# Kernel tuning notes

Measured on AMD Instinct MI355X. Metric: run time of the kernel, lower is better.

The kernel has to match this reference:

```python
"""Hybrid streaming encoder trunk: one inference step for two request groups that share weights.

Per layer (DEPTH layers):
  h = RMSNorm(x) * (1 + scale1(c)) + shift1(c)
  z = h @ w_in + b_in, one combined projection whose columns are split between the mLSTM branch,
      the HGRN2 branch and the two per-channel merge gates
  mLSTM branch (8 heads x 256): causal depthwise conv (width 4) + SiLU on q/k columns, exponential
      input gate, sigmoid forget gate, running-max stabiliser, chunkwise-parallel matrix memory,
      per-head RMSNorm, sigmoid output gate, projection to D_MODEL
  HGRN2 branch (16 heads, key/forget dim 128, value dim 128): forget gate with layer-wise lower bound,
      key = 1 - forget, chunkwise gated linear recurrence, per-head RMSNorm, sigmoid output gate,
      projection to D_MODEL
  merged = sigmoid(gA) * branchA + sigmoid(gB) * branchB ; x += gate1(c) * (merged @ w_o)
  h = RMSNorm(x) * (1 + scale2(c)) + shift2(c) ; x += gate2(c) * (relu(h @ w_up)^2 @ w_down)
Final RMSNorm.

All recurrences are exact per-frame causal recurrences; chunks of CHUNK frames are only a blocking
device, so a frame reads itself and earlier frames (which is within the chunk-causal reach).

Inputs:
  x_prompt (BATCH, SEQ, D_MODEL)          first SEQ frames of BATCH new streams (positions 0..SEQ-1)
  x_sample (DEC_BATCH, DEC_SEQ, D_MODEL)  next frames of DEC_BATCH running streams (positions PAST_LEN..)
  cache_conv    (DEPTH, DEC_BATCH, CONV_W-1, 2*MA_WIDTH)   last pre-conv mLSTM q/k rows
  state_mlstm_C (DEPTH, DEC_BATCH, MA_HEADS, MA_HEAD_DIM, MA_HEAD_DIM)  stabilised matrix memory
  state_mlstm_n (DEPTH, DEC_BATCH, MA_HEADS, MA_HEAD_DIM)  stabilised normaliser
  state_mlstm_m (DEPTH, DEC_BATCH, MA_HEADS)               running-max stabiliser
  state_hgrn    (DEPTH, DEC_BATCH, HB_HEADS, HB_KEY_DIM, HB_VAL_DIM)  HGRN2 expanded state
  c_prompt (BATCH, D_MODEL), c_sample (DEC_BATCH, D_MODEL)  conditioning vectors
  weights with leading DEPTH axis (final_g is (D_MODEL,))
Returns the tuple
  (y_prompt (BATCH, SEQ, D_MODEL), y_sample (DEC_BATCH, DEC_SEQ, D_MODEL),
   conv_p (DEPTH, BATCH, CONV_W-1, 2*MA_WIDTH), C_p (DEPTH, BATCH, MA_HEADS, MA_HEAD_DIM, MA_HEAD_DIM),
   n_p (DEPTH, BATCH, MA_HEADS, MA_HEAD_DIM), m_p (DEPTH, BATCH, MA_HEADS),
   S_p (DEPTH, BATCH, HB_HEADS, HB_KEY_DIM, HB_VAL_DIM),
   conv_s, C_s, n_s, m_s, S_s  (same layouts with DEC_BATCH))
"""
import jax, jax.numpy as jnp
from jax import lax
import numpy as np

D_MODEL = 2048
BATCH = 4
SEQ = 4096
DEPTH = 4
DEC_BATCH = 8
DEC_SEQ = 16

CHUNK = 64
MA_HEADS = 8
MA_HEAD_DIM = 256
MA_WIDTH = MA_HEADS * MA_HEAD_DIM
CONV_W = 4
HB_HEADS = 16
HB_KEY_DIM = 128
HB_VAL_DIM = 128
HB_WIDTH = HB_HEADS * HB_KEY_DIM
HB_VWIDTH = HB_HEADS * HB_VAL_DIM
D_FF = 4 * D_MODEL
N_IN = 4 * MA_WIDTH + 2 * HB_WIDTH + 2 * HB_VWIDTH + 2 * D_MODEL + 2 * MA_HEADS
EPS = 1e-6
NEG = -1e30


def rmsnorm(x, g):
    xf = x.astype(jnp.float32)
    y = xf * lax.rsqrt(jnp.mean(xf * xf, axis=-1, keepdims=True) + EPS)
    return (y * g.astype(jnp.float32)).astype(x.dtype)


def head_rmsnorm(h, g):
    y = h * lax.rsqrt(jnp.mean(h * h, axis=-1, keepdims=True) + EPS)
    return y.reshape(h.shape[:2] + (-1,)) * g.astype(jnp.float32)


def to_chunks(a, L):
    B, T = a.shape[:2]
    return jnp.swapaxes(a.reshape((B, T // L, L) + a.shape[2:]), 0, 1)


def from_chunks(a):
    a = jnp.swapaxes(a, 0, 1)
    return a.reshape((a.shape[0], a.shape[1] * a.shape[2]) + a.shape[3:])


def causal_dwconv(buf, u, w, b):
    full = jnp.concatenate([buf.astype(jnp.float32), u], axis=1)
    T = u.shape[1]
    wf = w.astype(jnp.float32)
    y = b.astype(jnp.float32) + full[:, 0:T] * wf[0]
    for j in range(1, CONV_W):
        y = y + full[:, j:j + T] * wf[j]
    return y, full[:, -(CONV_W - 1):]


def mlstm_step(carry, inp):
    c_mat, n_vec, m_run = carry
    q, k, v, ig, lf = inp
    L = q.shape[1]
    mask = jnp.tril(jnp.ones((L, L), dtype=bool))
    b = jnp.swapaxes(jnp.cumsum(lf, axis=1), 1, 2)
    igt = jnp.swapaxes(ig, 1, 2)
    log_d = jnp.where(mask, b[..., :, None] - b[..., None, :] + igt[..., None, :], NEG)
    log_inter = b + m_run[..., None]
    m_t = jnp.maximum(log_inter, jnp.max(log_d, axis=-1))
    d = jnp.exp(log_d - m_t[..., None])
    w_inter = jnp.exp(log_inter - m_t)
    s = jnp.einsum('blhd,bshd->bhls', q, k) * d
    num = (jnp.einsum('bhls,bshv->blhv', s, v)
           + jnp.swapaxes(w_inter, 1, 2)[..., None] * jnp.einsum('blhd,bhdv->blhv', q, c_mat))
    qn = jnp.sum(s, axis=-1) + w_inter * jnp.einsum('blhd,bhd->bhl', q, n_vec)
    denom = jnp.maximum(jnp.abs(qn), jnp.exp(-m_t))
    h = num / jnp.swapaxes(denom, 1, 2)[..., None]
    w_last = jnp.swapaxes(d[..., -1, :], 1, 2)[..., None]
    decay = w_inter[..., -1]
    c_new = decay[..., None, None] * c_mat + jnp.einsum('bshd,bshv->bhdv', k * w_last, v)
    n_new = decay[..., None] * n_vec + jnp.sum(k * w_last, axis=1)
    return (c_new, n_new, m_t[..., -1]), h


def mlstm_scan(q, k, v, ig, lf, c0, n0, m0):
    L = min(CHUNK, q.shape[1])
    xs = (to_chunks(q, L), to_chunks(k, L), to_chunks(v, L), to_chunks(ig, L), to_chunks(lf, L))
    init = (c0.astype(jnp.float32), n0.astype(jnp.float32), m0.astype(jnp.float32))
    (c1, n1, m1), h = lax.scan(mlstm_step, init, xs)
    return from_chunks(h), c1, n1, m1


def hgrn_step(s_mat, inp):
    q, k, v, lf = inp
    L = q.shape[1]
    mask = jnp.tril(jnp.ones((L, L), dtype=bool))[:, :, None, None]
    b = jnp.cumsum(lf, axis=1)
    decay = jnp.exp(jnp.where(mask, b[:, :, None] - b[:, None, :], NEG))
    a = jnp.einsum('btshd,bshd->bhts', decay * q[:, :, None], k)
    o = jnp.einsum('bhts,bshv->bthv', a, v) + jnp.einsum('bthd,bhdv->bthv', q * jnp.exp(b), s_mat)
    b_last = b[:, -1]
    s_new = (jnp.exp(b_last)[..., None] * s_mat
             + jnp.einsum('bshd,bshv->bhdv', k * jnp.exp(b_last[:, None] - b), v))
    return s_new, o


def hgrn_scan(q, k, v, lf, s0):
    L = min(CHUNK, q.shape[1])
    xs = (to_chunks(q, L), to_chunks(k, L), to_chunks(v, L), to_chunks(lf, L))
    s1, o = lax.scan(hgrn_step, s0.astype(jnp.float32), xs)
    return from_chunks(o), s1


def mixer_block(h, conv_buf, c0, n0, m0, s0, lb, w_in, b_in, conv_w, conv_b,
                ma_norm, hb_norm, w_br_a, w_br_b, w_o):
    B, T, _ = h.shape
    dt = h.dtype
    z = (h @ w_in + b_in).astype(jnp.float32)
    cuts = [int(i) for i in np.cumsum([2 * MA_WIDTH, MA_WIDTH, MA_WIDTH, HB_WIDTH, HB_WIDTH,
                                      HB_VWIDTH, HB_VWIDTH, D_MODEL, D_MODEL, MA_HEADS])]
    qk_a, v_a, o_a, q_b, f_b, i_b, og_b, g_a, g_b, ig_a, fg_a = jnp.split(z, cuts, axis=-1)
    qk_a, new_buf = causal_dwconv(conv_buf, qk_a, conv_w, conv_b)
    q_a, k_a = jnp.split(jax.nn.silu(qk_a), 2, axis=-1)
    q_a = q_a.reshape(B, T, MA_HEADS, MA_HEAD_DIM)
    k_a = k_a.reshape(B, T, MA_HEADS, MA_HEAD_DIM) * (MA_HEAD_DIM ** -0.5)
    v_a = v_a.reshape(B, T, MA_HEADS, MA_HEAD_DIM)
    h_a, c1, n1, m1 = mlstm_scan(q_a, k_a, v_a, ig_a, jax.nn.log_sigmoid(fg_a), c0, n0, m0)
    y_a = head_rmsnorm(h_a, ma_norm) * jax.nn.sigmoid(o_a)
    lb = lb.astype(jnp.float32)
    f_gate = lb + (1.0 - lb) * jax.nn.sigmoid(f_b)
    log_f = jnp.log(f_gate)
    k_b = (1.0 - lb) * jax.nn.sigmoid(-f_b)
    q_b = jax.nn.silu(q_b)
    hshape = (B, T, HB_HEADS, HB_KEY_DIM)
    h_b, s1 = hgrn_scan(q_b.reshape(hshape), k_b.reshape(hshape),
                        i_b.reshape(B, T, HB_HEADS, HB_VAL_DIM), log_f.reshape(hshape), s0)
    y_b = head_rmsnorm(h_b, hb_norm) * jax.nn.sigmoid(og_b)
    merged = (jax.nn.sigmoid(g_a) * (y_a.astype(dt) @ w_br_a)
              + jax.nn.sigmoid(g_b) * (y_b.astype(dt) @ w_br_b))
    out = merged.astype(dt) @ w_o
    return out, new_buf, c1, n1, m1, s1


def trunk(x, c, conv_c, st_c, st_n, st_m, st_s, lb_all, ada_w, ada_b, norm1_g, norm2_g,
          w_in, b_in, conv_w, conv_b, ma_norm, hb_norm, w_br_a, w_br_b, w_o, w_up, w_down, final_g):
    cs = jax.nn.silu(c)
    bufs, cms, nvs, mrs, sms = [], [], [], [], []
    for l in range(DEPTH):
        mod = (cs @ ada_w[l] + ada_b[l])[:, None, :]
        sh1, sc1, g1, sh2, sc2, g2 = jnp.split(mod, 6, axis=-1)
        h = rmsnorm(x, norm1_g[l]) * (1 + sc1) + sh1
        out, buf, c1, n1, m1, s1 = mixer_block(h, conv_c[l], st_c[l], st_n[l], st_m[l], st_s[l], lb_all[l],
                                               w_in[l], b_in[l], conv_w[l], conv_b[l], ma_norm[l], hb_norm[l],
                                               w_br_a[l], w_br_b[l], w_o[l])
        x = x + (g1 * out).astype(x.dtype)
        h = rmsnorm(x, norm2_g[l]) * (1 + sc2) + sh2
        u = jnp.square(jax.nn.relu(h @ w_up[l]))
        x = x + (g2 * (u @ w_down[l])).astype(x.dtype)
        bufs.append(buf); cms.append(c1); nvs.append(n1); mrs.append(m1); sms.append(s1)
    y = rmsnorm(x, final_g)
    return y, jnp.stack(bufs), jnp.stack(cms), jnp.stack(nvs), jnp.stack(mrs), jnp.stack(sms)


def setup_inputs(seed: int = 0) -> dict:
    key = jax.random.key(seed)
    ks = jax.random.split(key, 32)
    f32 = jnp.float32

    def nrm(k, shape, s):
        return jax.random.normal(k, shape, f32) * s

    D = D_MODEL
    b_in = nrm(ks[13], (DEPTH, N_IN), 0.02)
    fg_off = jax.random.uniform(ks[14], (DEPTH, MA_HEADS), f32, minval=3.0, maxval=6.0)
    b_in = b_in.at[:, N_IN - MA_HEADS:].add(fg_off)
    return {
        'x_prompt': nrm(ks[0], (BATCH, SEQ, D), 1.0),
        'x_sample': nrm(ks[1], (DEC_BATCH, DEC_SEQ, D), 1.0),
        'cache_conv': nrm(ks[2], (DEPTH, DEC_BATCH, CONV_W - 1, 2 * MA_WIDTH), 1.0),
        'state_mlstm_C': nrm(ks[3], (DEPTH, DEC_BATCH, MA_HEADS, MA_HEAD_DIM, MA_HEAD_DIM), 0.1),
        'state_mlstm_n': nrm(ks[4], (DEPTH, DEC_BATCH, MA_HEADS, MA_HEAD_DIM), 0.1),
        'state_mlstm_m': nrm(ks[5], (DEPTH, DEC_BATCH, MA_HEADS), 1.0),
        'state_hgrn': nrm(ks[6], (DEPTH, DEC_BATCH, HB_HEADS, HB_KEY_DIM, HB_VAL_DIM), 0.3),
        'c_prompt': nrm(ks[7], (BATCH, D), 1.0),
        'c_sample': nrm(ks[8], (DEC_BATCH, D), 1.0),
        'ada_w': nrm(ks[9], (DEPTH, D, 6 * D), 0.5 * D ** -0.5),
        'ada_b': nrm(ks[10], (DEPTH, 6 * D), 0.02),
        'norm1_g': 1.0 + nrm(ks[11], (DEPTH, D), 0.02),
        'norm2_g': 1.0 + nrm(ks[12], (DEPTH, D), 0.02),
        'w_in': nrm(ks[15], (DEPTH, D, N_IN), D ** -0.5),
        'b_in': b_in,
        'conv_w': nrm(ks[16], (DEPTH, CONV_W, 2 * MA_WIDTH), 0.5),
        'conv_b': nrm(ks[17], (DEPTH, 2 * MA_WIDTH), 0.02),
        'ma_norm': 1.0 + nrm(ks[18], (DEPTH, MA_WIDTH), 0.02),
        'hgrn_lb_raw': nrm(ks[19], (DEPTH, HB_WIDTH), 1.0),
        'hb_norm': 1.0 + nrm(ks[20], (DEPTH, HB_VWIDTH), 0.02),
        'w_br_a': nrm(ks[21], (DEPTH, MA_WIDTH, D), MA_WIDTH ** -0.5),
        'w_br_b': nrm(ks[22], (DEPTH, HB_VWIDTH, D), HB_VWIDTH ** -0.5),
        'w_o': nrm(ks[23], (DEPTH, D, D), D ** -0.5),
        'w_up': nrm(ks[24], (DEPTH, D, D_FF), D ** -0.5),
        'w_down': nrm(ks[25], (DEPTH, D_FF, D), D_FF ** -0.5),
        'final_g': 1.0 + nrm(ks[26], (D,), 0.02),
    }


def reference(x_prompt, x_sample, cache_conv, state_mlstm_C, state_mlstm_n, state_mlstm_m, state_hgrn,
              c_prompt, c_sample, ada_w, ada_b, norm1_g, norm2_g, w_in, b_in, conv_w, conv_b, ma_norm,
              hgrn_lb_raw, hb_norm, w_br_a, w_br_b, w_o, w_up, w_down, final_g):
    lb_sm = jax.nn.softmax(hgrn_lb_raw.astype(jnp.float32), axis=0)
    lb_all = jnp.cumsum(lb_sm, axis=0) - lb_sm[0]
    weights = (ada_w, ada_b, norm1_g, norm2_g, w_in, b_in, conv_w, conv_b, ma_norm, hb_norm,
               w_br_a, w_br_b, w_o, w_up, w_down, final_g)
    bp = x_prompt.shape[0]
    f32 = jnp.float32
    z_conv = jnp.zeros((DEPTH, bp, CONV_W - 1, 2 * MA_WIDTH), f32)
    z_c = jnp.zeros((DEPTH, bp, MA_HEADS, MA_HEAD_DIM, MA_HEAD_DIM), f32)
    z_n = jnp.zeros((DEPTH, bp, MA_HEADS, MA_HEAD_DIM), f32)
    z_m = jnp.zeros((DEPTH, bp, MA_HEADS), f32)
    z_s = jnp.zeros((DEPTH, bp, HB_HEADS, HB_KEY_DIM, HB_VAL_DIM), f32)
    y_prompt, conv_p, c_p, n_p, m_p, s_p = trunk(x_prompt, c_prompt, z_conv, z_c, z_n, z_m, z_s,
                                                 lb_all, *weights)
    y_sample, conv_s, c_s, n_s, m_s, s_s = trunk(x_sample, c_sample, cache_conv, state_mlstm_C,
                                                 state_mlstm_n, state_mlstm_m, state_hgrn,
                                                 lb_all, *weights)
    return (y_prompt, y_sample, conv_p, c_p, n_p, m_p, s_p, conv_s, c_s, n_s, m_s, s_s)
```

## Files before the change

### kernel.hip

```cpp
#include <hip/hip_runtime.h>
#include <cstdio>
#include <cstdint>
#ifndef MK_PER_PHASE
#define MK_PER_PHASE 0
#endif
namespace pg8 {
#define PG8_LAS __attribute__((address_space(3)))
typedef unsigned short bf16_t;
typedef short bf16x8 __attribute__((ext_vector_type(8)));
typedef float f32x4 __attribute__((ext_vector_type(4)));
typedef unsigned u32x4 __attribute__((ext_vector_type(4)));
constexpr int BM = 256, BK = 64, HALF = 128, HTB = HALF * BK * 2  , STAGE_BYTES = 8 * HTB, NXCD = 8, WGM = 8;

__host__ __device__ __forceinline__ int lds_byte(int r, int c) { const int st = (r >> 4) * 2 + (c >> 5), rr = r & 15, cc = c & 31, ob = rr * 64 + cc * 2; return st * 1024 + (ob ^ (((ob >> 9) & 1) << 5)); }
__host__ __device__ __forceinline__ void stage_rc(int b, int& R, int& C) { const int st = b / 1024, sb = b % 1024, swz = sb ^ (((sb >> 9) & 1) << 5); R = (st >> 1) * 16 + swz / 64; C = (st & 1) * 32 + (swz % 64) / 2; }
__host__ __device__ __forceinline__ int perm32(int rho) { const int n = rho >> 4, i = rho & 15; return 8 * (i >> 2) + 4 * n + (i & 3); }

struct Unit { int pm, pn; };
struct Gemm { const bf16_t* A; const bf16_t* Bt; int M, N, K; };

struct StaticOrder {
    int nM, nN, nwg, G, c;
    __host__ __device__ void init(int M, int N, int G_, int c_) { nM = M / BM; nN = N / BM; nwg = nM * nN; G = G_; c = c_; }
    __host__ __device__ bool next(int i, Unit& u) const {
        const long L = (long)i * G + c; if (L >= nwg) return false;
        int wgid = (int)L; { const int q = nwg / NXCD, r = nwg % NXCD, xcd = wgid % NXCD, off = wgid / NXCD; wgid = (xcd < r ? xcd * (q + 1) : r * (q + 1) + (xcd - r) * q) + off; }
        const int nig = WGM * nN, gid = wgid / nig, fm = gid * WGM, gsz = (nM - fm) < WGM ? (nM - fm) : WGM;
        u.pm = fm + ((wgid % nig) % gsz); u.pn = (wgid % nig) / gsz; return true;
    }
    __device__ __forceinline__ void a_ready(const Unit&) const {}
    __device__ __forceinline__ void done(const Unit&) const {}
};

__device__ __forceinline__ unsigned cvt_pk_bf16(float lo, float hi) { unsigned r; asm volatile("v_cvt_pk_bf16_f32 %0, %1, %2" : "=v"(r) : "v"(lo), "v"(hi)); return r; }
typedef float f32x2 __attribute__((ext_vector_type(2)));
template <class Epi, class Sched, bool ALIGN_EPI = false, bool SP2 = false>
__device__ __forceinline__ void gemm_phase(PG8_LAS unsigned char* lds, const Gemm g, const Sched& S, const Epi& E) {
    int tid_ = threadIdx.x; asm volatile("" : "+v"(tid_));
    const int tid = tid_, wid = __builtin_amdgcn_readfirstlane(tid >> 6), lane = tid & 63, wr = wid >> 2, wc = wid & 3, fr = lane & 15, fq = lane >> 4;
    const int K = g.K, nt = K / BK;
    unsigned voffA[2], voffB[2];
#pragma unroll
    for (int i = 0; i < 2; ++i) { int R, C; stage_rc(tid * 16 + i * 8192, R, C); const int Rb = Epi::PERM ? ((R & ~31) + perm32(R & 31)) : R;
        voffA[i] = (unsigned)(R * K + C) * 2u; voffB[i] = (unsigned)(Rb * K + C) * 2u; }
    const size_t kstep = (size_t)(BK * 2);
    const size_t hstep = (size_t)HALF * K * 2;
    const size_t tstep = 2 * hstep;
    const unsigned ldsw = (unsigned)wid * 1024u;
    const int aoff = lds_byte(wr * 64 + fr, fq * 8), boff = lds_byte(wc * 32 + fr, fq * 8);
#define PG8_SA(b, h) (((b) * 2 + (h)) * HTB)
#define PG8_SB(b, h) ((4 + (b) * 2 + (h)) * HTB)
#define PG8_STAGE(bufoff, gbase, voff) do { _Pragma("unroll") for (int _i = 0; _i < 2; ++_i) \
        __builtin_amdgcn_global_load_lds((const unsigned*)((const char*)(gbase) + (voff)[_i]), (PG8_LAS unsigned*)(lds + (bufoff) + ldsw + _i * 8192), 16, 0, 0); } while (0)
#define PG8_LDA(dst, b, h) do { _Pragma("unroll") for (int m = 0; m < 4; ++m) _Pragma("unroll") for (int k = 0; k < 2; ++k) dst[m][k] = *(const PG8_LAS bf16x8*)(lds + PG8_SA(b, h) + aoff + m * 2048 + k * 1024); } while (0)
#define PG8_LDB(dst, b, h) do { _Pragma("unroll") for (int n = 0; n < 2; ++n) _Pragma("unroll") for (int k = 0; k < 2; ++k) dst[n][k] = *(const PG8_LAS bf16x8*)(lds + PG8_SB(b, h) + boff + n * 2048 + k * 1024); } while (0)
#define PG8_MMA(ai, bj, At, Bt) do { __builtin_amdgcn_s_setprio(1); _Pragma("unroll") for (int m = 0; m < 4; ++m) _Pragma("unroll") for (int n = 0; n < 2; ++n) _Pragma("unroll") for (int k = 0; k < 2; ++k) \
        acc[ai][bj][m][n] = __builtin_amdgcn_mfma_f32_16x16x32_bf16(Bt[n][k], At[m][k], acc[ai][bj][m][n], 0, 0, 0); __builtin_amdgcn_s_setprio(0); } while (0)
#define PG8_WAIT_V(n) asm volatile("s_waitcnt vmcnt(" #n ")" ::: "memory")
#define PG8_WAIT_L(n) asm volatile("s_waitcnt lgkmcnt(" #n ")" ::: "memory")
#define PG8_BAR __builtin_amdgcn_s_barrier()
#define PG8_SCHED __builtin_amdgcn_sched_barrier(0)
    Unit cur, nxt; int ui = 0;
    if (!S.next(0, cur)) return;
    f32x4 acc[2][2][4][2];
#pragma unroll
    for (int a = 0; a < 2; ++a)
#pragma unroll
        for (int b = 0; b < 2; ++b)
#pragma unroll
            for (int m = 0; m < 4; ++m)
#pragma unroll
                for (int n = 0; n < 2; ++n) acc[a][b][m][n] = (f32x4){0.f, 0.f, 0.f, 0.f};
    bf16x8 At[4][2], B0[2][2], B1[2][2];
    const char* cA = (const char*)g.A + (size_t)cur.pm * tstep; const char* cB = (const char*)g.Bt + (size_t)cur.pn * tstep;
    S.a_ready(cur);
    if constexpr (SP2) {
        PG8_STAGE(PG8_SB(0, 0), cB, voffB); PG8_STAGE(PG8_SB(0, 1), cB + hstep, voffB); PG8_STAGE(PG8_SA(0, 0), cA, voffA); PG8_STAGE(PG8_SA(0, 1), cA + hstep, voffA);
        if (wr == 1) PG8_BAR;
        PG8_WAIT_V(2); PG8_BAR;
        PG8_STAGE(PG8_SB(1, 0), cB + kstep, voffB); PG8_STAGE(PG8_SA(1, 0), cA + kstep, voffA); PG8_STAGE(PG8_SB(1, 1), cB + hstep + kstep, voffB);
        PG8_WAIT_V(6); PG8_BAR;
    } else {
        PG8_STAGE(PG8_SB(0, 0), cB, voffB); PG8_STAGE(PG8_SA(0, 0), cA, voffA); PG8_STAGE(PG8_SB(0, 1), cB + hstep, voffB); PG8_STAGE(PG8_SA(0, 1), cA + hstep, voffA);
        if (wr == 1) PG8_BAR;
        PG8_WAIT_V(4); PG8_BAR;
        PG8_STAGE(PG8_SB(1, 0), cB + kstep, voffB); PG8_STAGE(PG8_SA(1, 0), cA + kstep, voffA); PG8_STAGE(PG8_SB(1, 1), cB + hstep + kstep, voffB);
        PG8_WAIT_V(6); PG8_BAR;
    }
    for (;;) {
        const bool has_next = S.next(ui + 1, nxt);
        const char* nA = has_next ? (const char*)g.A + (size_t)nxt.pm * tstep : cA; const char* nB = has_next ? (const char*)g.Bt + (size_t)nxt.pn * tstep : cB;
        for (int t = 0; t < nt; t += 2) {
            const bool last = (t == nt - 2);
            const char* a1 = cA + (size_t)(t + 1) * kstep;
            const char* a2 = last ? nA : cA + (size_t)(t + 2) * kstep; const char* b2 = last ? nB : cB + (size_t)(t + 2) * kstep;
            const char* a3 = a2 + kstep; const char* b3 = b2 + kstep;
            if (last && has_next) S.a_ready(nxt);
            if constexpr (SP2) {
            PG8_LDB(B0, 0, 0); PG8_LDB(B1, 0, 1); PG8_SCHED; PG8_LDA(At, 0, 0); PG8_STAGE(PG8_SA(1, 1), a1 + hstep, voffA);
            PG8_WAIT_V(8); PG8_WAIT_L(0); PG8_BAR; PG8_MMA(0, 0, At, B0); PG8_MMA(0, 1, At, B1); PG8_BAR; PG8_SCHED;
            PG8_LDA(At, 0, 1); PG8_STAGE(PG8_SB(0, 0), b2, voffB); PG8_STAGE(PG8_SB(0, 1), b2 + hstep, voffB); PG8_STAGE(PG8_SA(0, 0), a2, voffA);
            PG8_WAIT_V(8); PG8_WAIT_L(0); PG8_BAR; PG8_MMA(1, 0, At, B0); PG8_MMA(1, 1, At, B1); PG8_BAR; PG8_SCHED;
            PG8_LDB(B0, 1, 0); PG8_LDB(B1, 1, 1); PG8_SCHED; PG8_LDA(At, 1, 0); PG8_STAGE(PG8_SA(0, 1), a2 + hstep, voffA);
            PG8_WAIT_V(8); PG8_WAIT_L(0); PG8_BAR; PG8_MMA(0, 0, At, B0); PG8_MMA(0, 1, At, B1); PG8_BAR; PG8_SCHED;
            PG8_LDA(At, 1, 1); PG8_STAGE(PG8_SB(1, 0), b3, voffB); PG8_STAGE(PG8_SB(1, 1), b3 + hstep, voffB); PG8_STAGE(PG8_SA(1, 0), a3, voffA);
            PG8_WAIT_V(8); PG8_WAIT_L(0); PG8_BAR; PG8_MMA(1, 0, At, B0); PG8_MMA(1, 1, At, B1); PG8_BAR; PG8_SCHED;
            } else {
            PG8_LDB(B0, 0, 0); PG8_SCHED; PG8_LDA(At, 0, 0); PG8_STAGE(PG8_SA(1, 1), a1 + hstep, voffA);
            PG8_WAIT_L(8); PG8_BAR; PG8_WAIT_L(0); PG8_MMA(0, 0, At, B0); PG8_BAR; PG8_SCHED;
            PG8_LDB(B1, 0, 1); PG8_STAGE(PG8_SB(0, 0), b2, voffB);
            PG8_BAR; PG8_WAIT_L(0); PG8_MMA(0, 1, At, B1); PG8_BAR;
            PG8_LDA(At, 0, 1); PG8_STAGE(PG8_SA(0, 0), a2, voffA);
            PG8_BAR; PG8_WAIT_L(0); PG8_MMA(1, 0, At, B0); PG8_BAR; PG8_SCHED;
            PG8_STAGE(PG8_SB(0, 1), b2 + hstep, voffB);
            PG8_WAIT_V(6); PG8_BAR; PG8_MMA(1, 1, At, B1); PG8_BAR;
            PG8_LDB(B0, 1, 0); PG8_SCHED; PG8_LDA(At, 1, 0); PG8_STAGE(PG8_SA(0, 1), a2 + hstep, voffA);
            PG8_WAIT_L(8); PG8_BAR; PG8_WAIT_L(0); PG8_MMA(0, 0, At, B0); PG8_BAR; PG8_SCHED;
            PG8_LDB(B1, 1, 1); PG8_STAGE(PG8_SB(1, 0), b3, voffB);
            PG8_BAR; PG8_WAIT_L(0); PG8_MMA(0, 1, At, B1); PG8_BAR;
            PG8_LDA(At, 1, 1); PG8_STAGE(PG8_SA(1, 0), a3, voffA);
            PG8_BAR; PG8_WAIT_L(0); PG8_MMA(1, 0, At, B0); PG8_BAR; PG8_SCHED;
            PG8_STAGE(PG8_SB(1, 1), b3 + hstep, voffB);
            PG8_WAIT_V(6); PG8_BAR; PG8_MMA(1, 1, At, B1); PG8_BAR;
            }
        }
        if constexpr (ALIGN_EPI) { if (wr == 0) PG8_BAR; }
        if constexpr (!Epi::AFTER_DRAIN) { E(acc, cur, wr, wc, fr, fq); S.done(cur); }
        if (!has_next) break;
#pragma unroll
        for (int a = 0; a < 2; ++a)
#pragma unroll
            for (int b = 0; b < 2; ++b)
#pragma unroll
                for (int m = 0; m < 4; ++m)
#pragma unroll
                    for (int n = 0; n < 2; ++n) acc[a][b][m][n] = (f32x4){0.f, 0.f, 0.f, 0.f};
        cur = nxt; cA = nA; cB = nB; ++ui;
        if constexpr (ALIGN_EPI) { if (wr == 1) PG8_BAR; }
    }
    PG8_WAIT_V(0);
    if constexpr (!ALIGN_EPI) { if (wr == 0) PG8_BAR; }
    PG8_BAR;
    if constexpr (Epi::AFTER_DRAIN) { E.fused(acc, cur, wr, wc, fr, fq, lds, wid, lane); S.done(cur); }
#undef PG8_SA
#undef PG8_SB
#undef PG8_STAGE
#undef PG8_LDA
#undef PG8_LDB
#undef PG8_MMA
#undef PG8_WAIT_V
#undef PG8_WAIT_L
#undef PG8_BAR
#undef PG8_SCHED
}
}

constexpr int D = 2048, NB = 4, SEQ = 4096, DEPTH = 4, NSB = 8, SSEQ = 16;
constexpr int MPR = NB * SEQ;
constexpr int MS = NSB * SSEQ;
constexpr int M = MPR + MS;
constexpr int MP = 16640;
constexpr int NIN = 20496, NINP = 20736;
constexpr int DFF = 8192;
constexpr int ZQK = 0, ZVA = 4096, ZOA = 6144, ZQB = 8192, ZFB = 10240, ZIB = 12288, ZOGB = 14336, ZGA = 16384, ZGB = 18432, ZGT = 20480;
constexpr int MODW = 6 * D;
constexpr float EPS = 1e-6f;
constexpr int NCHUNKS = NB * (SEQ / 64) + NSB;

__device__ __forceinline__ int row_batch(int r) { int b = r < MPR ? (r >> 12) : 4 + ((r - MPR) >> 4); return b > 11 ? 11 : b; }
__device__ __forceinline__ float bf2f(unsigned short b) { return __uint_as_float(((unsigned)b) << 16); }
__device__ __forceinline__ float sigm(float x) { return 1.0f / (1.0f + __expf(-x)); }

namespace pg8 {
__device__ __forceinline__ void unpack8(const u32x4 w, float (&f)[8]) {
    f[0] = __uint_as_float(w.x << 16); f[1] = __uint_as_float(w.x & 0xffff0000u); f[2] = __uint_as_float(w.y << 16); f[3] = __uint_as_float(w.y & 0xffff0000u);
    f[4] = __uint_as_float(w.z << 16); f[5] = __uint_as_float(w.z & 0xffff0000u); f[6] = __uint_as_float(w.w << 16); f[7] = __uint_as_float(w.w & 0xffff0000u);
}
struct EpiZ {
    static constexpr bool PERM = true, AFTER_DRAIN = false;
    bf16_t* Z; const float* bias; float* G;
    __device__ __forceinline__ void operator()(const f32x4 (&acc)[2][2][4][2], const Unit& u, int wr, int wc, int fr, int fq) const {
        const int row0 = u.pm * BM + wr * 64 + fr, col0 = u.pn * BM + wc * 32 + 8 * fq;
        f32x4 bv[2][2];
#pragma unroll
        for (int bj = 0; bj < 2; ++bj)
#pragma unroll
            for (int n = 0; n < 2; ++n) bv[bj][n] = *(const f32x4*)(bias + col0 + bj * HALF + 4 * n);
        const bool gates = (u.pn == 80) && (wc == 0) && (fq < 2);
#pragma unroll
        for (int ai = 0; ai < 2; ++ai)
#pragma unroll
            for (int m = 0; m < 4; ++m) { const int row = row0 + ai * HALF + m * 16; bf16_t* rowp = Z + (size_t)row * NINP + col0;
#pragma unroll
                for (int bj = 0; bj < 2; ++bj) { const f32x4 v0 = acc[ai][bj][m][0] + bv[bj][0], v1 = acc[ai][bj][m][1] + bv[bj][1];
                    u32x4 w; w.x = cvt_pk_bf16(v0[0], v0[1]); w.y = cvt_pk_bf16(v0[2], v0[3]); w.z = cvt_pk_bf16(v1[0], v1[1]); w.w = cvt_pk_bf16(v1[2], v1[3]);
                    *(u32x4*)(rowp + bj * HALF) = w;
                    if (bj == 0 && gates) { float* gp = G + (size_t)row * 16 + 8 * fq; *(f32x4*)gp = v0; *(f32x4*)(gp + 4) = v1; } } }
    }
};
struct EpiGateTmp {
    static constexpr bool PERM = true, AFTER_DRAIN = false;
    const bf16_t* Zg; float* T;
    __device__ __forceinline__ void operator()(const f32x4 (&acc)[2][2][4][2], const Unit& u, int wr, int wc, int fr, int fq) const {
        const int row0 = u.pm * BM + wr * 64 + fr, col0 = u.pn * BM + wc * 32 + 8 * fq;
#pragma unroll
        for (int ai = 0; ai < 2; ++ai)
#pragma unroll
            for (int m = 0; m < 4; ++m) { const int row = row0 + ai * HALF + m * 16;
#pragma unroll
                for (int bj = 0; bj < 2; ++bj) { const int c = col0 + bj * HALF; float gz[8]; unpack8(*(const u32x4*)(Zg + (size_t)row * NINP + c), gz);
                    f32x4 v0 = acc[ai][bj][m][0], v1 = acc[ai][bj][m][1];
#pragma unroll
                    for (int j = 0; j < 4; ++j) { v0[j] *= sigm(gz[j]); v1[j] *= sigm(gz[4 + j]); }
                    float* tp = T + (size_t)row * D + c; *(f32x4*)tp = v0; *(f32x4*)(tp + 4) = v1; } }
    }
};
struct EpiMerge {
    static constexpr bool PERM = true, AFTER_DRAIN = false;
    const bf16_t* Zg; const float* T; bf16_t* O;
    __device__ __forceinline__ void operator()(const f32x4 (&acc)[2][2][4][2], const Unit& u, int wr, int wc, int fr, int fq) const {
        const int row0 = u.pm * BM + wr * 64 + fr, col0 = u.pn * BM + wc * 32 + 8 * fq;
#pragma unroll
        for (int ai = 0; ai < 2; ++ai)
#pragma unroll
            for (int m = 0; m < 4; ++m) { const int row = row0 + ai * HALF + m * 16;
#pragma unroll
                for (int bj = 0; bj < 2; ++bj) { const int c = col0 + bj * HALF; float gz[8]; unpack8(*(const u32x4*)(Zg + (size_t)row * NINP + c), gz);
                    const float* tp = T + (size_t)row * D + c; f32x4 v0 = *(const f32x4*)tp, v1 = *(const f32x4*)(tp + 4);
#pragma unroll
                    for (int j = 0; j < 4; ++j) { v0[j] += acc[ai][bj][m][0][j] * sigm(gz[j]); v1[j] += acc[ai][bj][m][1][j] * sigm(gz[4 + j]); }
                    u32x4 w; w.x = cvt_pk_bf16(v0[0], v0[1]); w.y = cvt_pk_bf16(v0[2], v0[3]); w.z = cvt_pk_bf16(v1[0], v1[1]); w.w = cvt_pk_bf16(v1[2], v1[3]);
                    *(u32x4*)(O + (size_t)row * D + c) = w; } }
    }
};
struct EpiResid {
    static constexpr bool PERM = false, AFTER_DRAIN = false;
    float* X; const float* gate;
    __device__ __forceinline__ void operator()(const f32x4 (&acc)[2][2][4][2], const Unit& u, int wr, int wc, int fr, int fq) const {
        const int row0 = u.pm * BM + wr * 64 + fr, col0 = u.pn * BM + wc * 32 + 4 * fq;
#pragma unroll
        for (int ai = 0; ai < 2; ++ai)
#pragma unroll
            for (int m = 0; m < 4; ++m) { const int row = row0 + ai * HALF + m * 16; const float* gp = gate + (size_t)row_batch(row) * MODW + col0; float* xp = X + (size_t)row * D + col0;
#pragma unroll
                for (int bj = 0; bj < 2; ++bj)
#pragma unroll
                    for (int n = 0; n < 2; ++n) { const int o = bj * HALF + n * 16; const f32x4 gv = *(const f32x4*)(gp + o), xv = *(const f32x4*)(xp + o); *(f32x4*)(xp + o) = xv + gv * acc[ai][bj][m][n]; }
                asm volatile("" ::: "memory"); }
    }
};
struct EpiRelu2 {
    static constexpr bool PERM = true, AFTER_DRAIN = false;
    bf16_t* O; int ldc;
    __device__ __forceinline__ void operator()(const f32x4 (&acc)[2][2][4][2], const Unit& u, int wr, int wc, int fr, int fq) const {
        const int row0 = u.pm * BM + wr * 64 + fr, col0 = u.pn * BM + wc * 32 + 8 * fq;
#pragma unroll
        for (int ai = 0; ai < 2; ++ai)
#pragma unroll
            for (int m = 0; m < 4; ++m) { bf16_t* rowp = O + (size_t)(row0 + ai * HALF + m * 16) * ldc + col0;
#pragma unroll
                for (int bj = 0; bj < 2; ++bj) { f32x4 v0 = acc[ai][bj][m][0], v1 = acc[ai][bj][m][1];
#pragma unroll
                    for (int j = 0; j < 4; ++j) { const float a = fmaxf(v0[j], 0.f), b = fmaxf(v1[j], 0.f); v0[j] = a * a; v1[j] = b * b; }
                    u32x4 w; w.x = cvt_pk_bf16(v0[0], v0[1]); w.y = cvt_pk_bf16(v0[2], v0[3]); w.z = cvt_pk_bf16(v1[0], v1[1]); w.w = cvt_pk_bf16(v1[2], v1[3]);
                    *(u32x4*)(rowp + bj * HALF) = w; } }
    }
};
}

constexpr size_t MiB = 1u << 20;
constexpr size_t WS_CTL = 0, CTL_ZERO_BYTES = 1 * MiB;
constexpr size_t WS_MOD = 1 * MiB;
constexpr size_t WS_LB = 4 * MiB;
constexpr size_t WS_BIN = 4 * MiB + 65536;
constexpr size_t WS_E1 = 5 * MiB, WS_E2 = 8 * MiB;
constexpr size_t WS_G = 11 * MiB;
constexpr size_t WS_W = 16 * MiB;
constexpr size_t W_WIN = 0, W_WBA = 81 * MiB, W_WBB = 89 * MiB, W_WO = 97 * MiB, W_WUP = 105 * MiB, W_WDN = 137 * MiB, W_LAYER = 169 * MiB;
constexpr size_t WS_X = 692 * MiB;
constexpr size_t WS_H = 822 * MiB;
constexpr size_t WS_Z = 887 * MiB;
constexpr size_t WS_QA = 1546 * MiB;
constexpr size_t WS_KA = 1611 * MiB;
constexpr size_t WS_QB = 1676 * MiB;
constexpr size_t WS_KB = 1741 * MiB;
constexpr size_t WS_HA = 1806 * MiB;
constexpr size_t WS_HB = 1936 * MiB;
constexpr size_t WS_END = 2066 * MiB;
static_assert((size_t)NINP * D * 2 <= 81 * MiB && (size_t)MP * NINP * 2 <= (WS_QA - WS_Z) && (size_t)MP * D * 2 == 65 * MiB && WS_W + 4 * W_LAYER <= WS_X, "ws map");
constexpr int CW_BAR = 4096;

constexpr size_t O_YP = 0, O_YS = O_YP + (size_t)MPR * D, O_CONVP = O_YS + (size_t)MS * D, O_CP = O_CONVP + (size_t)DEPTH * NB * 3 * 4096,
    O_NP = O_CP + (size_t)DEPTH * NB * 8 * 65536, O_MP = O_NP + (size_t)DEPTH * NB * 8 * 256, O_SP = O_MP + (size_t)DEPTH * NB * 8,
    O_CONVS = O_SP + (size_t)DEPTH * NB * 16 * 16384, O_CS = O_CONVS + (size_t)DEPTH * NSB * 3 * 4096, O_NS = O_CS + (size_t)DEPTH * NSB * 8 * 65536,
    O_MS = O_NS + (size_t)DEPTH * NSB * 8 * 256, O_SS = O_MS + (size_t)DEPTH * NSB * 8, O_END = O_SS + (size_t)DEPTH * NSB * 16 * 16384;

constexpr int RING_OFF = 0, RING_BYTES = 131072;
constexpr int LDS_BYTES = 155648;
constexpr int MISC_OFF = LDS_BYTES - 256;
constexpr int SC_Q = 0, SC_K = 33792, SC_VT = 67584, SC_VW = 79104, SC_CT = 90624, SC_P = 132864, SC_H = 142080, SC_END = 151296;
constexpr int LQB = 528;
constexpr int LVB = 144;
constexpr int HS_Q = 0, HS_K = 17408, HS_VT = 34816, HS_ST = 44032, HS_P = 61440, HS_H = 70656;
constexpr int LHB = 272;
static_assert(SC_END <= MISC_OFF, "LDS map");

#define GAS __attribute__((address_space(1)))
#define LAS __attribute__((address_space(3)))
#define DI __device__ __forceinline__
typedef unsigned short bf16;
typedef float f32x4 __attribute__((ext_vector_type(4)));
typedef unsigned u32x2 __attribute__((ext_vector_type(2)));
typedef unsigned u32x4 __attribute__((ext_vector_type(4)));
typedef short bf16x8 __attribute__((ext_vector_type(8)));
typedef GAS unsigned gu32;
#define RLX_AGENT __ATOMIC_RELAXED, __HIP_MEMORY_SCOPE_AGENT
#define LDS_WAIT() asm volatile("s_waitcnt lgkmcnt(0)" ::: "memory")
#define VM_WAIT() asm volatile("s_waitcnt vmcnt(0)" ::: "memory")
DI unsigned f2bf(float f) { unsigned u = __float_as_uint(f); return (u + 0x7fffu + ((u >> 16) & 1u)) >> 16; }
DI unsigned pk2(float lo, float hi) { return f2bf(lo) | (f2bf(hi) << 16); }
DI float wave_sum(float v) {
#pragma unroll
    for (int o = 1; o < 64; o <<= 1) v += __shfl_xor(v, o);
    return v;
}
DI float logsig(float x) { return fminf(x, 0.f) - __logf(1.0f + __expf(-fabsf(x))); }
#define XB_TMO      128
#define XB_XCNT(j)  (256  + 64 * (j))
#define XB_XSUB(j)  (1280 + 64 * (j))
#define XB_XGEN(j)  (2304 + 64 * (j))
#define XB_TOP      3328
#define XB_TOPGEN   3392
#define XCD_BAR_WORDS 3456
#define XB_SPIN_CAP (1u << 18)

__device__ __forceinline__ unsigned xb_ld(unsigned* p)              { return __hip_atomic_load(p, __ATOMIC_RELAXED, __HIP_MEMORY_SCOPE_AGENT); }
__device__ __forceinline__ unsigned xb_add(unsigned* p, unsigned v) { return __hip_atomic_fetch_add(p, v, __ATOMIC_RELAXED, __HIP_MEMORY_SCOPE_AGENT); }
__device__ __forceinline__ unsigned xb_xcc_id() { return (unsigned)__builtin_amdgcn_s_getreg((3 << 11) | 20) & 0xFu; }
#define XB_SPIN(cond, bar) do { unsigned _sp = 0; while (cond) { __builtin_amdgcn_s_sleep(1); \
    if ((++_sp & 255u) == 0u) { if (xb_ld(&(bar)[XB_TMO])) break; if (_sp > XB_SPIN_CAP) { atomicAdd(&(bar)[XB_TMO], 1u); break; } } } } while (0)

struct XcdBarrier {
    unsigned* bar; unsigned x;
    volatile LAS unsigned* st;
};

__device__ __forceinline__ XcdBarrier xcd_barrier_post(unsigned* bar, volatile LAS unsigned* st) {
    XcdBarrier b; b.bar = bar; b.x = xb_xcc_id(); b.st = st;
    if (threadIdx.x == 0) (void)xb_add(&bar[XB_XCNT(b.x)], 1u);
    return b;
}
__device__ __forceinline__ void xcd_barrier_complete(unsigned* bar, unsigned x, unsigned& nloc, unsigned& nx) {
    const unsigned G = gridDim.x * gridDim.y * gridDim.z;
    unsigned sum, cnt, mine, sp = 0u;
    for (;;) {
        sum = 0u; cnt = 0u; mine = 0u;
#pragma unroll
        for (unsigned j = 0; j < 16; ++j) { const unsigned c = xb_ld(&bar[XB_XCNT(j)]); sum += c; cnt += (c > 0u) ? 1u : 0u; mine = (j == x) ? c : mine; }
        if (sum == G) break;
        __builtin_amdgcn_s_sleep(1);
        if ((++sp & 255u) == 0u) { if (xb_ld(&bar[XB_TMO])) break; if (sp > XB_SPIN_CAP) { atomicAdd(&bar[XB_TMO], 1u); break; } }
    }
    nloc = mine > 0u ? mine : 1u; nx = cnt > 0u ? cnt : 1u;
}

__device__ __forceinline__ void xcd_barrier(const XcdBarrier& b) {
    asm volatile("s_waitcnt vmcnt(0)" ::: "memory");
    __syncthreads();
    if (threadIdx.x == 0) {
        unsigned* bar = b.bar;
        __builtin_amdgcn_s_waitcnt(0);
        unsigned nloc = b.st[0], nx = b.st[1];
        if (nloc == 0u) { xcd_barrier_complete(bar, b.x, nloc, nx); b.st[0] = nloc; b.st[1] = nx; }
        const unsigned old = xb_add(&bar[XB_XSUB(b.x)], 1u);
        const unsigned gen = old / nloc;
        if (old + 1u == (gen + 1u) * nloc) {
            __builtin_amdgcn_fence(__ATOMIC_RELEASE, "agent");
            asm volatile("s_waitcnt vmcnt(0)" ::: "memory");
            const unsigned og = xb_add(&bar[XB_TOP], 1u);
            const unsigned tg = og / nx;
            if (og + 1u == (tg + 1u) * nx) xb_add(&bar[XB_TOPGEN], 1u);
            else XB_SPIN(xb_ld(&bar[XB_TOPGEN]) == tg, bar);
            __builtin_amdgcn_fence(__ATOMIC_ACQUIRE, "agent");
            xb_add(&bar[XB_XGEN(b.x)], 1u);
            asm volatile("s_waitcnt vmcnt(0)" ::: "memory");
        } else {
            XB_SPIN(xb_ld(&bar[XB_XGEN(b.x)]) == gen, bar);
            __builtin_amdgcn_fence(__ATOMIC_ACQUIRE, "agent");
            asm volatile("s_waitcnt vmcnt(0)" ::: "memory");
        }
    }
    __syncthreads();
}

struct Ctx { LAS unsigned char* lds; unsigned char* ws; const float* const* in; float* out; int tid, lane, wave, G, bid; };

DI void p0_transpose_item(const float* W, int K, int Nsrc, int Npad, bf16* WT, LAS float* scr, int item, int lane) {
    const int nblk = Npad / 64, kb = item / nblk, nb = item % nblk, k0 = 64 * kb, n0 = 64 * nb;
    const int nq = lane & 15, kr = lane >> 4; const int n = n0 + 4 * nq; const bool ok = n < Nsrc;
    f32x4 v[16];
#pragma unroll
    for (int i = 0; i < 16; ++i) v[i] = ok ? *(const GAS f32x4*)(W + (size_t)(k0 + 4 * i + kr) * Nsrc + n) : (f32x4){0.f, 0.f, 0.f, 0.f};
#pragma unroll
    for (int i = 0; i < 16; ++i) { LAS float* s = scr + (4 * i + kr) * 65 + 4 * nq; s[0] = v[i].x; s[1] = v[i].y; s[2] = v[i].z; s[3] = v[i].w; }
    LDS_WAIT(); asm volatile("" ::: "memory");
#pragma unroll
    for (int j = 0; j < 8; ++j) { const int pr = lane + 64 * j, nn = pr >> 3, c = pr & 7; const LAS float* s = scr + (8 * c) * 65 + nn;
        u32x4 o; o.x = pk2(s[0 * 65], s[1 * 65]); o.y = pk2(s[2 * 65], s[3 * 65]); o.z = pk2(s[4 * 65], s[5 * 65]); o.w = pk2(s[6 * 65], s[7 * 65]);
        *(GAS u32x4*)(WT + (size_t)(n0 + nn) * K + k0 + 8 * c) = o; }
    LDS_WAIT(); asm volatile("" ::: "memory");
}

DI void p0_prologue(const Ctx& F) {
    const float* const* in = F.in;
    const int gw = F.bid * 8 + F.wave, NGW = F.G * 8;
    const int gt = F.bid * 512 + F.tid, NGT = F.G * 512;
    {
        LAS float* scr = (LAS float*)(F.lds + F.wave * 16640);
        constexpr int I0 = 32 * (NINP / 64), I1 = 32 * 32, I4 = 32 * 128, I5 = 128 * 32, IL = I0 + 3 * I1 + I4 + I5;
        for (int it = gw; it < DEPTH * IL; it += NGW) {
            const int l = it / IL; int r = it % IL;
            unsigned char* wl = F.ws + WS_W + (size_t)l * W_LAYER;
            if (r < I0) { p0_transpose_item(in[13] + (size_t)l * D * NIN, D, NIN, NINP, (bf16*)(wl + W_WIN), scr, r, F.lane); continue; } r -= I0;
            if (r < I1) { p0_transpose_item(in[20] + (size_t)l * D * D, D, D, D, (bf16*)(wl + W_WBA), scr, r, F.lane); continue; } r -= I1;
            if (r < I1) { p0_transpose_item(in[21] + (size_t)l * D * D, D, D, D, (bf16*)(wl + W_WBB), scr, r, F.lane); continue; } r -= I1;
            if (r < I1) { p0_transpose_item(in[22] + (size_t)l * D * D, D, D, D, (bf16*)(wl + W_WO), scr, r, F.lane); continue; } r -= I1;
            if (r < I4) { p0_transpose_item(in[23] + (size_t)l * D * DFF, D, DFF, DFF, (bf16*)(wl + W_WUP), scr, r, F.lane); continue; } r -= I4;
            p0_transpose_item(in[24] + (size_t)l * DFF * D, DFF, D, D, (bf16*)(wl + W_WDN), scr, r, F.lane);
        }
    }
    __syncthreads();
    {
        LAS float* csT = (LAS float*)F.lds;
        LAS float* red = (LAS float*)(F.lds + 98304);
        for (int i = F.tid; i < 12 * D; i += 512) { const int r = i / D, k = i % D; const float c = r < 4 ? in[7][r * D + k] : in[8][(r - 4) * D + k]; csT[k * 12 + r] = c * sigm(c); }
        __syncthreads();
        float* MOD = (float*)(F.ws + WS_MOD);
        for (int u = F.bid; u < DEPTH * (MODW / 64); u += F.G) {
            const int l = u / (MODW / 64), j = (u % (MODW / 64)) * 64 + F.lane;
            const float* wp = in[9] + (size_t)l * D * MODW + (size_t)(256 * F.wave) * MODW + j;
            float acc[12];
#pragma unroll
            for (int r = 0; r < 12; ++r) acc[r] = 0.f;
#pragma unroll 32
            for (int k = 0; k < 256; ++k) { const float w = wp[(size_t)k * MODW]; const LAS f32x4* cp = (const LAS f32x4*)(csT + (256 * F.wave + k) * 12);
                const f32x4 c0 = cp[0], c1 = cp[1], c2 = cp[2];
                acc[0] += c0[0] * w; acc[1] += c0[1] * w; acc[2] += c0[2] * w; acc[3] += c0[3] * w; acc[4] += c1[0] * w; acc[5] += c1[1] * w; acc[6] += c1[2] * w; acc[7] += c1[3] * w;
                acc[8] += c2[0] * w; acc[9] += c2[1] * w; acc[10] += c2[2] * w; acc[11] += c2[3] * w; }
#pragma unroll
            for (int r = 0; r < 12; ++r) red[(F.wave * 12 + r) * 64 + F.lane] = acc[r];
            __syncthreads();
            for (int i = F.tid; i < 12 * 64; i += 512) { const int r = i / 64, c = i % 64; float s = 0.f;
#pragma unroll
                for (int w = 0; w < 8; ++w) s += red[(w * 12 + r) * 64 + c];
                const int jj = (u % (MODW / 64)) * 64 + c; MOD[((size_t)l * 12 + r) * MODW + jj] = s + in[10][(size_t)l * MODW + jj]; }
            __syncthreads();
        }
    }
    {
        f32x4* X4 = (f32x4*)(F.ws + WS_X); const f32x4* xp = (const f32x4*)in[0]; const f32x4* xs = (const f32x4*)in[1];
        const size_t n_p = (size_t)MPR * D / 4, n_s = (size_t)MS * D / 4, n_all = (size_t)MP * D / 4;
        for (size_t i = gt; i < n_all; i += NGT) X4[i] = i < n_p ? xp[i] : (i < n_p + n_s ? xs[i - n_p] : (f32x4){0.f, 0.f, 0.f, 0.f});
        const size_t pad0 = (size_t)M * D * 2 / 16, pad1 = (size_t)MP * D * 2 / 16;
        u32x4* h4 = (u32x4*)(F.ws + WS_H); u32x4* a4 = (u32x4*)(F.ws + WS_QA); u32x4* b4 = (u32x4*)(F.ws + WS_KA);
        for (size_t i = pad0 + gt; i < pad1; i += NGT) { const u32x4 z = {0u, 0u, 0u, 0u}; h4[i] = z; a4[i] = z; b4[i] = z; }
    }
    {
        float* LB = (float*)(F.ws + WS_LB);
        for (int d = gt; d < 2048; d += NGT) { float r[4], mx = -1e30f;
#pragma unroll
            for (int l = 0; l < 4; ++l) { r[l] = in[18][l * 2048 + d]; mx = fmaxf(mx, r[l]); }
            float e[4], s = 0.f;
#pragma unroll
            for (int l = 0; l < 4; ++l) { e[l] = __expf(r[l] - mx); s += e[l]; }
            const float inv = 1.0f / s; float cum = 0.f;
#pragma unroll
            for (int l = 0; l < 4; ++l) { if (l > 0) cum += e[l] * inv; LB[l * 2048 + d] = cum; } }
        float* BIN = (float*)(F.ws + WS_BIN);
        for (int i = gt; i < DEPTH * NINP; i += NGT) { const int l = i / NINP, c = i % NINP; BIN[i] = c < NIN ? in[14][(size_t)l * NIN + c] : 0.f; }
    }
}

DI void norm_phase(const Ctx& F, const float* gain, const float* modl  , int sh_off, int sc_off) {
    const int gw = F.bid * 8 + F.wave, NGW = F.G * 8;
    const float* X = (const float*)(F.ws + WS_X); bf16* H = (bf16*)(F.ws + WS_H);
    for (int row = gw; row < M; row += NGW) {
        const GAS f32x4* xr = (const GAS f32x4*)(X + (size_t)row * D) + F.lane;
        f32x4 v[8]; float ss = 0.f;
#pragma unroll
        for (int j = 0; j < 8; ++j) { v[j] = xr[64 * j]; ss += (v[j].x * v[j].x + v[j].y * v[j].y) + (v[j].z * v[j].z + v[j].w * v[j].w); }
        const float rs = rsqrtf(wave_sum(ss) * (1.0f / D) + EPS);
        const float* mb = modl + (size_t)row_batch(row) * MODW;
        GAS u32x2* o8 = (GAS u32x2*)(H + (size_t)row * D) + F.lane;
#pragma unroll
        for (int j = 0; j < 8; ++j) { const int c = 4 * F.lane + 256 * j; const f32x4 g = *(const f32x4*)(gain + c), sc = *(const f32x4*)(mb + sc_off + c), sh = *(const f32x4*)(mb + sh_off + c);
            const f32x4 y = (v[j] * rs) * g * (sc + 1.0f) + sh; u32x2 w; w.x = pk2(y.x, y.y); w.y = pk2(y.z, y.w); o8[64 * j] = w; }
    }
}
DI void final_norm_phase(const Ctx& F) {
    const int gw = F.bid * 8 + F.wave, NGW = F.G * 8;
    const float* X = (const float*)(F.ws + WS_X); const float* gain = F.in[25];
    for (int row = gw; row < M; row += NGW) {
        const GAS f32x4* xr = (const GAS f32x4*)(X + (size_t)row * D) + F.lane;
        f32x4 v[8]; float ss = 0.f;
#pragma unroll
        for (int j = 0; j < 8; ++j) { v[j] = xr[64 * j]; ss += (v[j].x * v[j].x + v[j].y * v[j].y) + (v[j].z * v[j].z + v[j].w * v[j].w); }
        const float rs = rsqrtf(wave_sum(ss) * (1.0f / D) + EPS);
        GAS f32x4* o = (GAS f32x4*)(F.out + (size_t)row * D) + F.lane;
#pragma unroll
        for (int j = 0; j < 8; ++j) { const f32x4 g = *(const f32x4*)(gain + 4 * F.lane + 256 * j); o[64 * j] = (v[j] * rs) * g; }
    }
}

DI void prep_phase(const Ctx& F, int l) {
    const bf16* Z = (const bf16*)(F.ws + WS_Z);
    bf16* QA = (bf16*)(F.ws + WS_QA); bf16* KA = (bf16*)(F.ws + WS_KA); bf16* QB = (bf16*)(F.ws + WS_QB); bf16* KB = (bf16*)(F.ws + WS_KB);
    float* E1 = (float*)(F.ws + WS_E1); float* E2 = (float*)(F.ws + WS_E2);
    const float* LB = (const float*)(F.ws + WS_LB) + l * 2048;
    constexpr int NCONV = M / 16, NHG = NCHUNKS * 8;
    for (int it = F.bid; it < NCONV + NHG; it += F.G) {
        if (it < NCONV) {
            const int r0 = it * 16, c0 = 8 * F.tid; const bool sample = r0 >= MPR;
            const int t0 = sample ? 0 : (r0 & (SEQ - 1)); const int bs = sample ? (r0 - MPR) >> 4 : (r0 >> 12);
            float w[4][8], cb[8];
#pragma unroll
            for (int j = 0; j < 4; ++j) { const f32x4 a = *(const f32x4*)(F.in[15] + ((size_t)l * 4 + j) * 4096 + c0), b = *(const f32x4*)(F.in[15] + ((size_t)l * 4 + j) * 4096 + c0 + 4);
                w[j][0] = a.x; w[j][1] = a.y; w[j][2] = a.z; w[j][3] = a.w; w[j][4] = b.x; w[j][5] = b.y; w[j][6] = b.z; w[j][7] = b.w; }
            { const f32x4 a = *(const f32x4*)(F.in[16] + (size_t)l * 4096 + c0), b = *(const f32x4*)(F.in[16] + (size_t)l * 4096 + c0 + 4);
                cb[0] = a.x; cb[1] = a.y; cb[2] = a.z; cb[3] = a.w; cb[4] = b.x; cb[5] = b.y; cb[6] = b.z; cb[7] = b.w; }
            float z0[8], z1[8], z2[8];
            if (t0 == 0) {
                if (sample) { const float* cc = F.in[2] + (((size_t)l * NSB + bs) * 3) * 4096 + c0;
#pragma unroll
                    for (int e = 0; e < 8; ++e) { z0[e] = cc[e]; z1[e] = cc[4096 + e]; z2[e] = cc[8192 + e]; } }
                else {
#pragma unroll
                    for (int e = 0; e < 8; ++e) { z0[e] = 0.f; z1[e] = 0.f; z2[e] = 0.f; } }
            } else {
                pg8::unpack8(*(const u32x4*)(Z + (size_t)(r0 - 3) * NINP + c0), z0); pg8::unpack8(*(const u32x4*)(Z + (size_t)(r0 - 2) * NINP + c0), z1); pg8::unpack8(*(const u32x4*)(Z + (size_t)(r0 - 1) * NINP + c0), z2);
            }
            const bool last = sample || (t0 + 16 == SEQ);
            float* cout = F.out + (sample ? O_CONVS + (((size_t)l * NSB + bs) * 3) * 4096 : O_CONVP + (((size_t)l * NB + bs) * 3) * 4096) + c0;
#pragma unroll
            for (int rr = 0; rr < 16; ++rr) {
                float z3[8]; pg8::unpack8(*(const u32x4*)(Z + (size_t)(r0 + rr) * NINP + c0), z3);
                float y[8];
#pragma unroll
                for (int e = 0; e < 8; ++e) { const float a = cb[e] + w[0][e] * z0[e] + w[1][e] * z1[e] + w[2][e] * z2[e] + w[3][e] * z3[e]; y[e] = a * sigm(a); }
                if (c0 < 2048) { u32x4 o; o.x = pk2(y[0], y[1]); o.y = pk2(y[2], y[3]); o.z = pk2(y[4], y[5]); o.w = pk2(y[6], y[7]); *(u32x4*)(QA + (size_t)(r0 + rr) * D + c0) = o; }
                else { u32x4 o; o.x = pk2(y[0] * 0.0625f, y[1] * 0.0625f); o.y = pk2(y[2] * 0.0625f, y[3] * 0.0625f); o.z = pk2(y[4] * 0.0625f, y[5] * 0.0625f); o.w = pk2(y[6] * 0.0625f, y[7] * 0.0625f);
                    *(u32x4*)(KA + (size_t)(r0 + rr) * D + (c0 - 2048)) = o; }
                if (last && rr >= 13) { float* cp = cout + (size_t)(rr - 13) * 4096; *(f32x4*)cp = (f32x4){z3[0], z3[1], z3[2], z3[3]}; *(f32x4*)(cp + 4) = (f32x4){z3[4], z3[5], z3[6], z3[7]}; }
#pragma unroll
                for (int e = 0; e < 8; ++e) { z0[e] = z1[e]; z1[e] = z2[e]; z2[e] = z3[e]; }
            }
        } else {
            const int hi = it - NCONV, ci = hi >> 3, cbase = (hi & 7) * 256, d = F.tid & 255, hf = F.tid >> 8;
            const bool sample = ci >= NB * 64; const int r0 = sample ? MPR + (ci - NB * 64) * 16 : ci * 64; const int Tv = sample ? 16 : 64;
            LAS unsigned char* FBs = F.lds; LAS unsigned char* QBs = F.lds + 32768; LAS float* xch = (LAS float*)(F.lds + 65536);
#pragma unroll
            for (int i = 0; i < 4; ++i) { const int idx = F.tid + 512 * i, rr = idx >> 5, sg = idx & 31;
                if (rr < Tv) { *(LAS u32x4*)(FBs + rr * 512 + sg * 16) = *(const GAS u32x4*)(Z + (size_t)(r0 + rr) * NINP + ZFB + cbase + 8 * sg);
                               *(LAS u32x4*)(QBs + rr * 512 + sg * 16) = *(const GAS u32x4*)(Z + (size_t)(r0 + rr) * NINP + ZQB + cbase + 8 * sg); } }
            __syncthreads();
            const float lb = LB[cbase + d], oml = 1.0f - lb;
            float bc[32]; float run = 0.f;
#pragma unroll
            for (int i = 0; i < 32; ++i) { const int t = 32 * hf + i;
                if (t < Tv) { const float fb = fminf(fmaxf(bf2f(*(const LAS unsigned short*)(FBs + t * 512 + d * 2)), -30.f), 30.f); const float f = lb + oml / (1.0f + __expf(-fb)); run += fmaxf(__logf(f), -60.0f); }
                bc[i] = run; }
            if (hf == 0) xch[d] = run;
            __syncthreads();
            const float base = hf ? xch[d] : 0.f; const float bR = hf ? base : run;
            if (hf) { E1[(size_t)ci * 2048 + cbase + d] = __expf(bR); E2[(size_t)ci * 2048 + cbase + d] = __expf(run); }
#pragma unroll
            for (int i = 0; i < 32; ++i) { const int t = 32 * hf + i;
                if (t < Tv) { const float fb = fminf(fmaxf(bf2f(*(const LAS unsigned short*)(FBs + t * 512 + d * 2)), -30.f), 30.f), qv = bf2f(*(const LAS unsigned short*)(QBs + t * 512 + d * 2));
                    const float e = __expf(-fb), s = 1.0f / (1.0f + e), bt = base + bc[i];
                    const float q = qv * sigm(qv) * __expf(bt - bR), k = oml * e * s * __expf(bR - bt);
                    *(LAS unsigned short*)(QBs + t * 512 + d * 2) = (unsigned short)f2bf(q); *(LAS unsigned short*)(FBs + t * 512 + d * 2) = (unsigned short)f2bf(k); } }
            __syncthreads();
#pragma unroll
            for (int i = 0; i < 4; ++i) { const int idx = F.tid + 512 * i, rr = idx >> 5, sg = idx & 31;
                if (rr < Tv) { *(GAS u32x4*)(QB + (size_t)(r0 + rr) * D + cbase + 8 * sg) = *(const LAS u32x4*)(QBs + rr * 512 + sg * 16);
                               *(GAS u32x4*)(KB + (size_t)(r0 + rr) * D + cbase + 8 * sg) = *(const LAS u32x4*)(FBs + rr * 512 + sg * 16); } }
            __syncthreads();
        }
    }
}

DI void headnorm_phase(const Ctx& F, int l) {
    const int gw = F.bid * 8 + F.wave, NGW = F.G * 8;
    const bf16* Z = (const bf16*)(F.ws + WS_Z); const bf16* HA = (const bf16*)(F.ws + WS_HA); const bf16* HB = (const bf16*)(F.ws + WS_HB);
    bf16* YA = (bf16*)(F.ws + WS_QA); bf16* YB = (bf16*)(F.ws + WS_KA);
    const float* ga = F.in[17] + (size_t)l * 2048; const float* gb = F.in[19] + (size_t)l * 2048;
    for (int row = gw; row < M; row += NGW) {
        u32x4 ha[4], hb[4], oa[4], ob[4];
#pragma unroll
        for (int j = 0; j < 4; ++j) { const int c = 512 * j + 8 * F.lane;
            ha[j] = *(const GAS u32x4*)(HA + (size_t)row * D + c); hb[j] = *(const GAS u32x4*)(HB + (size_t)row * D + c);
            oa[j] = *(const GAS u32x4*)(Z + (size_t)row * NINP + ZOA + c); ob[j] = *(const GAS u32x4*)(Z + (size_t)row * NINP + ZOGB + c); }
#pragma unroll
        for (int j = 0; j < 4; ++j) { const int c = 512 * j + 8 * F.lane;
            { float hv[8], ov[8]; pg8::unpack8(ha[j], hv); pg8::unpack8(oa[j], ov); float ss = 0.f;
#pragma unroll
              for (int e = 0; e < 8; ++e) ss += hv[e] * hv[e];
#pragma unroll
              for (int o = 1; o < 32; o <<= 1) ss += __shfl_xor(ss, o);
              const float rs = rsqrtf(ss * (1.0f / 256.0f) + EPS); const f32x4 g0 = *(const f32x4*)(ga + c), g1 = *(const f32x4*)(ga + c + 4); float y[8];
#pragma unroll
              for (int e = 0; e < 8; ++e) y[e] = hv[e] * rs * (e < 4 ? g0[e] : g1[e - 4]) * sigm(ov[e]);
              u32x4 w; w.x = pk2(y[0], y[1]); w.y = pk2(y[2], y[3]); w.z = pk2(y[4], y[5]); w.w = pk2(y[6], y[7]); *(GAS u32x4*)(YA + (size_t)row * D + c) = w; }
            { float hv[8], ov[8]; pg8::unpack8(hb[j], hv); pg8::unpack8(ob[j], ov); float ss = 0.f;
#pragma unroll
              for (int e = 0; e < 8; ++e) ss += hv[e] * hv[e];
#pragma unroll
              for (int o = 1; o < 16; o <<= 1) ss += __shfl_xor(ss, o);
              const float rs = rsqrtf(ss * (1.0f / 128.0f) + EPS); const f32x4 g0 = *(const f32x4*)(gb + c), g1 = *(const f32x4*)(gb + c + 4); float y[8];
#pragma unroll
              for (int e = 0; e < 8; ++e) y[e] = hv[e] * rs * (e < 4 ? g0[e] : g1[e - 4]) * sigm(ov[e]);
              u32x4 w; w.x = pk2(y[0], y[1]); w.y = pk2(y[2], y[3]); w.z = pk2(y[4], y[5]); w.w = pk2(y[6], y[7]); *(GAS u32x4*)(YB + (size_t)row * D + c) = w; }
        }
    }
}

DI bf16x8 frag(const LAS unsigned char* base, int row, int ldb, int kbyte) { return *(const LAS bf16x8*)(base + row * ldb + kbyte); }
DI bf16x8 frag_t(const LAS unsigned char* base, int k0, int ldb, int col) {
    const LAS unsigned short* p = (const LAS unsigned short*)(base + k0 * ldb + col * 2); bf16x8 r;
#pragma unroll
    for (int j = 0; j < 8; ++j) r[j] = (short)p[j * (ldb / 2)];
    return r;
}
#define MFMA16(a, b, c) __builtin_amdgcn_mfma_f32_16x16x32_bf16((a), (b), (c), 0, 0, 0)

DI void mlstm_unit(LAS unsigned char* lds, const bf16* QA, const bf16* KA, const bf16* Z, const float* G, bf16* HA,
                   int row0, int nchunk, int Tv, int h, int vs, const float* C0, const float* n0, const float* m0p, float* Cout, float* nout, float* mout) {
    int tid_ = threadIdx.x; asm volatile("" : "+v"(tid_));
    const int tid = tid_, lane = tid & 63, W = __builtin_amdgcn_readfirstlane(tid >> 6), g = lane >> 4, li = lane & 15;
    LAS unsigned char* Qs = lds + SC_Q; LAS unsigned char* Ks = lds + SC_K; LAS unsigned char* VT = lds + SC_VT; LAS unsigned char* VW = lds + SC_VW;
    LAS unsigned char* CTs = lds + SC_CT; LAS unsigned char* Ps = lds + SC_P; LAS unsigned char* Hs = lds + SC_H;
    f32x4 cacc[2][5];
#pragma unroll
    for (int di = 0; di < 2; ++di)
#pragma unroll
        for (int vi = 0; vi < 5; ++vi)
#pragma unroll
            for (int r = 0; r < 4; ++r) { const int d = 16 * (2 * W + di) + 4 * g + r; float v = 0.f;
                if (C0) { if (vi < 4) v = C0[(size_t)d * 256 + 64 * vs + 16 * vi + li]; else if (li == 0) v = n0[d]; }
                cacc[di][vi][r] = v; }
    float m_prev = m0p ? *m0p : 0.f;
    for (int i = tid; i < 16 * 72; i += 512) { const int rr = 64 + i / 72, cc = i % 72;
        *(LAS unsigned short*)(VT + rr * LVB + cc * 2) = (rr == 64 && cc < 64) ? (unsigned short)0x3F80 : (unsigned short)0; *(LAS unsigned short*)(VW + rr * LVB + cc * 2) = 0; }
    u32x4 pq[4], pk[4], pv; float pig, pfg;
#define ML_PREFETCH(c) do { const int r0_ = row0 + 64 * (c); \
        _Pragma("unroll") for (int i = 0; i < 4; ++i) { const int idx = tid + 512 * i, rr = idx >> 5, sg = idx & 31; \
            if (rr < Tv) { pq[i] = *(const GAS u32x4*)(QA + (size_t)(r0_ + rr) * D + 256 * h + 8 * sg); pk[i] = *(const GAS u32x4*)(KA + (size_t)(r0_ + rr) * D + 256 * h + 8 * sg); } \
            else { pq[i] = (u32x4){0u, 0u, 0u, 0u}; pk[i] = (u32x4){0u, 0u, 0u, 0u}; } } \
        { const int rr = tid >> 3, sg = tid & 7; pv = rr < Tv ? *(const GAS u32x4*)(Z + (size_t)(r0_ + rr) * NINP + ZVA + 256 * h + 64 * vs + 8 * sg) : (u32x4){0u, 0u, 0u, 0u}; } \
        pig = lane < Tv ? G[(size_t)(r0_ + lane) * 16 + h] : -1e30f; pfg = lane < Tv ? G[(size_t)(r0_ + lane) * 16 + 8 + h] : 0.f; } while (0)
    ML_PREFETCH(0);
    for (int c = 0; c < nchunk; ++c) {
        const int r0 = row0 + 64 * c;
        const float igv = pig; const float lfv = lane < Tv ? logsig(pfg) : 0.f;
        float bc = lfv;
#pragma unroll
        for (int o = 1; o < 64; o <<= 1) { const float y = __shfl_up(bc, o); if (lane >= o) bc += y; }
        float gm = igv - bc;
#pragma unroll
        for (int o = 1; o < 64; o <<= 1) { const float y = __shfl_up(gm, o); if (lane >= o) gm = fmaxf(gm, y); }
        const float mt = bc + fmaxf(gm, m_prev);
        const float winter = __expf(bc + m_prev - mt), enm = __expf(-mt);
        const float m_last = __shfl(mt, 63), b_last = __shfl(bc, 63);
        const float wlast = __expf(b_last - bc + igv - m_last);
        const float decay = __shfl(winter, 63);
#pragma unroll
        for (int i = 0; i < 4; ++i) { const int idx = tid + 512 * i, rr = idx >> 5, sg = idx & 31; *(LAS u32x4*)(Qs + rr * LQB + sg * 16) = pq[i]; *(LAS u32x4*)(Ks + rr * LQB + sg * 16) = pk[i]; }
        { const int rr = tid >> 3, sg = tid & 7; const float wl = __shfl(wlast, rr); float vv[8]; pg8::unpack8(pv, vv);
#pragma unroll
          for (int j = 0; j < 8; ++j) { *(LAS unsigned short*)(VT + (8 * sg + j) * LVB + rr * 2) = (unsigned short)f2bf(vv[j]); *(LAS unsigned short*)(VW + (8 * sg + j) * LVB + rr * 2) = (unsigned short)f2bf(vv[j] * wl); } }
        if (W == 0) *(LAS unsigned short*)(VW + 64 * LVB + lane * 2) = (unsigned short)f2bf(wlast);
#pragma unroll
        for (int di = 0; di < 2; ++di)
#pragma unroll
            for (int vi = 0; vi < 5; ++vi) { u32x2 w; w.x = pk2(cacc[di][vi][0], cacc[di][vi][1]); w.y = pk2(cacc[di][vi][2], cacc[di][vi][3]);
                *(LAS u32x2*)(CTs + (16 * vi + li) * LQB + (16 * (2 * W + di) + 4 * g) * 2) = w; }
        __syncthreads();
        if (c + 1 < nchunk) ML_PREFETCH(c + 1);
        {
            const int tt = W & 3, sh = W >> 2;
            f32x4 sacc[2] = {{0.f, 0.f, 0.f, 0.f}, {0.f, 0.f, 0.f, 0.f}};
#pragma unroll
            for (int kk = 0; kk < 8; ++kk) { const bf16x8 bq = frag(Qs, 16 * tt + li, LQB, 64 * kk + 16 * g);
#pragma unroll
                for (int i = 0; i < 2; ++i) { const bf16x8 ak = frag(Ks, 16 * (2 * sh + i) + li, LQB, 64 * kk + 16 * g); sacc[i] = MFMA16(ak, bq, sacc[i]); } }
            const int t = 16 * tt + li; const float bt = __shfl(bc, t), mtt = __shfl(mt, t);
#pragma unroll
            for (int i = 0; i < 2; ++i) { float p[4];
#pragma unroll
                for (int r = 0; r < 4; ++r) { const int s = 16 * (2 * sh + i) + 4 * g + r; const float bs = __shfl(bc, s), igs = __shfl(igv, s);
                    p[r] = (s <= t) ? sacc[i][r] * __expf(bt - bs + igs - mtt) : 0.f; }
                u32x2 w; w.x = pk2(p[0], p[1]); w.y = pk2(p[2], p[3]); *(LAS u32x2*)(Ps + t * LVB + (16 * (2 * sh + i) + 4 * g) * 2) = w; }
        }
        __syncthreads();
        {
            const int tt = W & 3, vh = W >> 2; const int vt0 = 2 * vh, vt1 = 2 * vh + 1;
            f32x4 a1[3], a2[3];
#pragma unroll
            for (int i = 0; i < 3; ++i) { a1[i] = (f32x4){0.f, 0.f, 0.f, 0.f}; a2[i] = (f32x4){0.f, 0.f, 0.f, 0.f}; }
#pragma unroll
            for (int kk = 0; kk < 2; ++kk) { const bf16x8 ap = frag(Ps, 16 * tt + li, LVB, 64 * kk + 16 * g);
                a1[0] = MFMA16(ap, frag(VT, 16 * vt0 + li, LVB, 64 * kk + 16 * g), a1[0]); a1[1] = MFMA16(ap, frag(VT, 16 * vt1 + li, LVB, 64 * kk + 16 * g), a1[1]);
                a1[2] = MFMA16(ap, frag(VT, 64 + li, LVB, 64 * kk + 16 * g), a1[2]); }
#pragma unroll
            for (int kk = 0; kk < 8; ++kk) { const bf16x8 aq = frag(Qs, 16 * tt + li, LQB, 64 * kk + 16 * g);
                a2[0] = MFMA16(aq, frag(CTs, 16 * vt0 + li, LQB, 64 * kk + 16 * g), a2[0]); a2[1] = MFMA16(aq, frag(CTs, 16 * vt1 + li, LQB, 64 * kk + 16 * g), a2[1]);
                a2[2] = MFMA16(aq, frag(CTs, 64 + li, LQB, 64 * kk + 16 * g), a2[2]); }
#pragma unroll
            for (int r = 0; r < 4; ++r) { const int t = 16 * tt + 4 * g + r; const float wi = __shfl(winter, t), en = __shfl(enm, t);
                const float o2 = a1[2][r] + wi * a2[2][r]; const float qn = __shfl(o2, lane & 48); const float inv = 1.0f / fmaxf(fabsf(qn), en);
                *(LAS unsigned short*)(Hs + t * LVB + (16 * vt0 + li) * 2) = (unsigned short)f2bf((a1[0][r] + wi * a2[0][r]) * inv); *(LAS unsigned short*)(Hs + t * LVB + (16 * vt1 + li) * 2) = (unsigned short)f2bf((a1[1][r] + wi * a2[1][r]) * inv); }
        }
#pragma unroll
        for (int di = 0; di < 2; ++di)
#pragma unroll
            for (int vi = 0; vi < 5; ++vi) cacc[di][vi] = cacc[di][vi] * decay;
#pragma unroll
        for (int kk = 0; kk < 2; ++kk) { bf16x8 ak[2];
#pragma unroll
            for (int di = 0; di < 2; ++di) ak[di] = frag_t(Ks, 32 * kk + 8 * g, LQB, 16 * (2 * W + di) + li);
#pragma unroll
            for (int vi = 0; vi < 5; ++vi) { const bf16x8 bv = frag(VW, 16 * vi + li, LVB, 64 * kk + 16 * g);
#pragma unroll
                for (int di = 0; di < 2; ++di) cacc[di][vi] = MFMA16(ak[di], bv, cacc[di][vi]); } }
        m_prev = m_last;
        __syncthreads();
        { const int rr = tid >> 3, sg = tid & 7; if (rr < Tv) *(GAS u32x4*)(HA + (size_t)(r0 + rr) * D + 256 * h + 64 * vs + 8 * sg) = *(const LAS u32x4*)(Hs + rr * LVB + sg * 16); }
    }
#undef ML_PREFETCH
#pragma unroll
    for (int di = 0; di < 2; ++di)
#pragma unroll
        for (int r = 0; r < 4; ++r) { const int d = 16 * (2 * W + di) + 4 * g + r;
#pragma unroll
            for (int vi = 0; vi < 4; ++vi) Cout[(size_t)d * 256 + 64 * vs + 16 * vi + li] = cacc[di][vi][r];
            if (vs == 0 && li == 0) nout[d] = cacc[di][4][r]; }
    if (vs == 0 && tid == 0) *mout = m_prev;
}

DI void hgrn_unit(LAS unsigned char* lds, const bf16* QB, const bf16* KB, const bf16* Z, const float* E1, const float* E2, bf16* HB,
                  int row0, int nchunk, int Tv, int h, int vs, int ci0, const float* S0, float* Sout) {
    int tid_ = threadIdx.x; asm volatile("" : "+v"(tid_));
    const int tid = tid_, lane = tid & 63, W = __builtin_amdgcn_readfirstlane(tid >> 6), g = lane >> 4, li = lane & 15;
    LAS unsigned char* Qs = lds + HS_Q; LAS unsigned char* Ks = lds + HS_K; LAS unsigned char* VT = lds + HS_VT; LAS unsigned char* STs = lds + HS_ST; LAS unsigned char* Ps = lds + HS_P; LAS unsigned char* Hs = lds + HS_H;
    f32x4 sacc[4];
#pragma unroll
    for (int vi = 0; vi < 4; ++vi)
#pragma unroll
        for (int r = 0; r < 4; ++r) sacc[vi][r] = S0 ? S0[(size_t)(16 * W + 4 * g + r) * 128 + 64 * vs + 16 * vi + li] : 0.f;
    u32x4 pq[2], pk[2], pv; f32x4 pe1, pe2;
#define HG_PREFETCH(c) do { const int r0_ = row0 + 64 * (c); \
        _Pragma("unroll") for (int i = 0; i < 2; ++i) { const int idx = tid + 512 * i, rr = idx >> 4, sg = idx & 15; \
            if (rr < Tv) { pq[i] = *(const GAS u32x4*)(QB + (size_t)(r0_ + rr) * D + 128 * h + 8 * sg); pk[i] = *(const GAS u32x4*)(KB + (size_t)(r0_ + rr) * D + 128 * h + 8 * sg); } \
            else { pq[i] = (u32x4){0u, 0u, 0u, 0u}; pk[i] = (u32x4){0u, 0u, 0u, 0u}; } } \
        { const int rr = tid >> 3, sg = tid & 7; pv = rr < Tv ? *(const GAS u32x4*)(Z + (size_t)(r0_ + rr) * NINP + ZIB + 128 * h + 64 * vs + 8 * sg) : (u32x4){0u, 0u, 0u, 0u}; } \
        pe1 = *(const GAS f32x4*)(E1 + (size_t)(ci0 + (c)) * 2048 + 128 * h + 16 * W + 4 * g); pe2 = *(const GAS f32x4*)(E2 + (size_t)(ci0 + (c)) * 2048 + 128 * h + 16 * W + 4 * g); } while (0)
    HG_PREFETCH(0);
    for (int c = 0; c < nchunk; ++c) {
        const int r0 = row0 + 64 * c;
        const f32x4 e2 = pe2;
        f32x4 smid[4];
#pragma unroll
        for (int vi = 0; vi < 4; ++vi) smid[vi] = sacc[vi] * pe1;
#pragma unroll
        for (int i = 0; i < 2; ++i) { const int idx = tid + 512 * i, rr = idx >> 4, sg = idx & 15; *(LAS u32x4*)(Qs + rr * LHB + sg * 16) = pq[i]; *(LAS u32x4*)(Ks + rr * LHB + sg * 16) = pk[i]; }
        { const int rr = tid >> 3, sg = tid & 7; const unsigned wv[4] = {pv.x, pv.y, pv.z, pv.w};
#pragma unroll
          for (int j = 0; j < 8; ++j) *(LAS unsigned short*)(VT + (8 * sg + j) * LVB + rr * 2) = (unsigned short)((j & 1) ? (wv[j >> 1] >> 16) : (wv[j >> 1] & 0xffffu)); }
#pragma unroll
        for (int vi = 0; vi < 4; ++vi) { u32x2 w; w.x = pk2(smid[vi][0], smid[vi][1]); w.y = pk2(smid[vi][2], smid[vi][3]); *(LAS u32x2*)(STs + (16 * vi + li) * LHB + (16 * W + 4 * g) * 2) = w; }
        __syncthreads();
        if (c + 1 < nchunk) HG_PREFETCH(c + 1);
        {
            const int tt = W & 3, sh = W >> 2;
            f32x4 a[2] = {{0.f, 0.f, 0.f, 0.f}, {0.f, 0.f, 0.f, 0.f}};
#pragma unroll
            for (int kk = 0; kk < 4; ++kk) { const bf16x8 bq = frag(Qs, 16 * tt + li, LHB, 64 * kk + 16 * g);
#pragma unroll
                for (int i = 0; i < 2; ++i) a[i] = MFMA16(frag(Ks, 16 * (2 * sh + i) + li, LHB, 64 * kk + 16 * g), bq, a[i]); }
            const int t = 16 * tt + li;
#pragma unroll
            for (int i = 0; i < 2; ++i) { float p[4];
#pragma unroll
                for (int r = 0; r < 4; ++r) { const int s = 16 * (2 * sh + i) + 4 * g + r; p[r] = (s <= t) ? a[i][r] : 0.f; }
                u32x2 w; w.x = pk2(p[0], p[1]); w.y = pk2(p[2], p[3]); *(LAS u32x2*)(Ps + t * LVB + (16 * (2 * sh + i) + 4 * g) * 2) = w; }
        }
        __syncthreads();
        {
            const int tt = W & 3, vh = W >> 2;
            f32x4 o[2] = {{0.f, 0.f, 0.f, 0.f}, {0.f, 0.f, 0.f, 0.f}};
#pragma unroll
            for (int kk = 0; kk < 2; ++kk) { const bf16x8 ap = frag(Ps, 16 * tt + li, LVB, 64 * kk + 16 * g);
#pragma unroll
                for (int i = 0; i < 2; ++i) o[i] = MFMA16(ap, frag(VT, 16 * (2 * vh + i) + li, LVB, 64 * kk + 16 * g), o[i]); }
#pragma unroll
            for (int kk = 0; kk < 4; ++kk) { const bf16x8 aq = frag(Qs, 16 * tt + li, LHB, 64 * kk + 16 * g);
#pragma unroll
                for (int i = 0; i < 2; ++i) o[i] = MFMA16(aq, frag(STs, 16 * (2 * vh + i) + li, LHB, 64 * kk + 16 * g), o[i]); }
#pragma unroll
            for (int r = 0; r < 4; ++r) { const int t = 16 * tt + 4 * g + r;
                *(LAS unsigned short*)(Hs + t * LVB + (16 * (2 * vh) + li) * 2) = (unsigned short)f2bf(o[0][r]); *(LAS unsigned short*)(Hs + t * LVB + (16 * (2 * vh + 1) + li) * 2) = (unsigned short)f2bf(o[1][r]); }
        }
#pragma unroll
        for (int vi = 0; vi < 4; ++vi) sacc[vi] = smid[vi];
#pragma unroll
        for (int kk = 0; kk < 2; ++kk) { const bf16x8 ak = frag_t(Ks, 32 * kk + 8 * g, LHB, 16 * W + li);
#pragma unroll
            for (int vi = 0; vi < 4; ++vi) sacc[vi] = MFMA16(ak, frag(VT, 16 * vi + li, LVB, 64 * kk + 16 * g), sacc[vi]); }
#pragma unroll
        for (int vi = 0; vi < 4; ++vi) sacc[vi] = sacc[vi] * e2;
        __syncthreads();
        { const int rr = tid >> 3, sg = tid & 7; if (rr < Tv) *(GAS u32x4*)(HB + (size_t)(r0 + rr) * D + 128 * h + 64 * vs + 8 * sg) = *(const LAS u32x4*)(Hs + rr * LVB + sg * 16); }
    }
#undef HG_PREFETCH
#pragma unroll
    for (int vi = 0; vi < 4; ++vi)
#pragma unroll
        for (int r = 0; r < 4; ++r) Sout[(size_t)(16 * W + 4 * g + r) * 128 + 64 * vs + 16 * vi + li] = sacc[vi][r];
}

DI void scan_phase(const Ctx& F, int l) {
    const bf16* Z = (const bf16*)(F.ws + WS_Z);
    const bf16* QA = (const bf16*)(F.ws + WS_QA); const bf16* KA = (const bf16*)(F.ws + WS_KA); const bf16* QB = (const bf16*)(F.ws + WS_QB); const bf16* KB = (const bf16*)(F.ws + WS_KB);
    const float* G = (const float*)(F.ws + WS_G); const float* E1 = (const float*)(F.ws + WS_E1); const float* E2 = (const float*)(F.ws + WS_E2);
    bf16* HA = (bf16*)(F.ws + WS_HA); bf16* HB = (bf16*)(F.ws + WS_HB);
    for (int u = F.bid; u < 768; u += F.G) {
        int type, idx, sample;
        if (u < 128) { type = 0; idx = u; sample = 0; } else if (u < 256) { type = 1; idx = u - 128; sample = 0; }
        else if (u < 384) { type = 1; idx = u - 256; sample = 1; } else if (u < 512) { type = 0; idx = u - 384; sample = 1; }
        else if (u < 640) { type = 1; idx = u - 512 + 128; sample = 1; } else { type = 0; idx = u - 640 + 128; sample = 1; }
        if (type == 0) {
            const int b = idx >> 5, h = (idx >> 2) & 7, vs = idx & 3;
            const size_t so = sample ? (size_t)l * NSB + b : (size_t)l * NB + b;
            const float* C0 = sample ? F.in[3] + (so * 8 + h) * 65536 : nullptr; const float* n0 = sample ? F.in[4] + (so * 8 + h) * 256 : nullptr; const float* m0 = sample ? F.in[5] + so * 8 + h : nullptr;
            float* Co = F.out + (sample ? O_CS : O_CP) + (so * 8 + h) * 65536; float* no = F.out + (sample ? O_NS : O_NP) + (so * 8 + h) * 256; float* mo = F.out + (sample ? O_MS : O_MP) + so * 8 + h;
            mlstm_unit(F.lds, QA, KA, Z, G, HA, sample ? MPR + b * SSEQ : b * SEQ, sample ? 1 : SEQ / 64, sample ? SSEQ : 64, h, vs, C0, n0, m0, Co, no, mo);
        } else {
            const int b = idx >> 5, h = (idx >> 1) & 15, vs = idx & 1;
            const size_t so = sample ? (size_t)l * NSB + b : (size_t)l * NB + b;
            const float* S0 = sample ? F.in[6] + (so * 16 + h) * 16384 : nullptr; float* So = F.out + (sample ? O_SS : O_SP) + (so * 16 + h) * 16384;
            hgrn_unit(F.lds, QB, KB, Z, E1, E2, HB, sample ? MPR + b * SSEQ : b * SEQ, sample ? 1 : SEQ / 64, sample ? SSEQ : 64, h, vs, sample ? NB * 64 + b : b * 64, S0, So);
        }
        __syncthreads();
    }
}

constexpr int NPH_LAYER = 10, NPHASES = 1 + DEPTH * NPH_LAYER + 1;
struct Args { const float* in[26]; float* out; unsigned char* ws; int ph_lo, ph_hi; };
static_assert(sizeof(Args) == 26 * 8 + 8 + 8 + 8, "Args has no padding");

__global__ void __launch_bounds__(512, 2) trunk_fwd(Args args) {
    extern __shared__ __attribute__((aligned(16))) unsigned char lds_raw[];
    Ctx F;
    F.lds = (LAS unsigned char*)lds_raw; F.ws = args.ws; F.in = args.in; F.out = args.out;
    F.tid = threadIdx.x; F.lane = F.tid & 63; F.wave = __builtin_amdgcn_readfirstlane(F.tid >> 6); F.G = gridDim.x; F.bid = blockIdx.x;
    volatile LAS unsigned* MISC = (volatile LAS unsigned*)(F.lds + MISC_OFF);
    if (F.tid < 64) MISC[F.tid] = 0u;
    __syncthreads();
    gu32* ctl = (gu32*)(F.ws + WS_CTL);
#if MK_PER_PHASE
#define GRID_BAR() do { } while (0)
#else
    XcdBarrier bar = xcd_barrier_post((unsigned*)(ctl + CW_BAR), MISC + 8);
#define GRID_BAR() xcd_barrier(bar)
#endif
    const int lo = args.ph_lo, hi = args.ph_hi;
#ifndef PH_MASK
#define PH_MASK 0xFFFFu
#endif
#define IN(k) (lo <= (k) && (k) < hi)
#define EN(j) ((PH_MASK >> (j)) & 1u)
#ifndef DUP_MASK
#define DUP_MASK 0x0u
#endif
#define DUP(j) ((int)((DUP_MASK >> (j)) & 1u))
#define BOTH(k) (IN(k) && IN((k) + 1))
    if (EN(10) && IN(0)) { for (int rep_ = 0; rep_ <= DUP(10); ++rep_) { p0_prologue(F); if (rep_ < DUP(10) || BOTH(0)) GRID_BAR(); } }
    for (int l = 0; l < DEPTH; ++l) {
        const int pb = 1 + NPH_LAYER * l;
        { int t_ = threadIdx.x; asm volatile("" : "+v"(t_)); F.tid = t_; F.lane = t_ & 63; F.wave = __builtin_amdgcn_readfirstlane(t_ >> 6); }
        unsigned char* wl = F.ws + WS_W + (size_t)l * W_LAYER;
        const float* modl = (const float*)(F.ws + WS_MOD) + (size_t)l * 12 * MODW;
        if (EN(0) && IN(pb + 0)) { for (int rep_ = 0; rep_ <= DUP(0); ++rep_) { norm_phase(F, F.in[11] + (size_t)l * D, modl, 0, D); if (rep_ < DUP(0) || BOTH(pb + 0)) GRID_BAR(); } }
        if (EN(1) && IN(pb + 1)) { for (int rep_ = 0; rep_ <= DUP(1); ++rep_) {
            pg8::Gemm gm{(const pg8::bf16_t*)(F.ws + WS_H), (const pg8::bf16_t*)(wl + W_WIN), MP, NINP, D}; pg8::StaticOrder S; S.init(MP, NINP, F.G, F.bid);
            pg8::EpiZ E{(pg8::bf16_t*)(F.ws + WS_Z), (const float*)(F.ws + WS_BIN) + (size_t)l * NINP, (float*)(F.ws + WS_G)};
            pg8::gemm_phase<pg8::EpiZ, pg8::StaticOrder, true, true>(F.lds + RING_OFF, gm, S, E);
            if (rep_ < DUP(1) || BOTH(pb + 1)) GRID_BAR();
        } }
        if (EN(2) && IN(pb + 2)) { for (int rep_ = 0; rep_ <= DUP(2); ++rep_) { prep_phase(F, l); if (rep_ < DUP(2) || BOTH(pb + 2)) GRID_BAR(); } }
        if (EN(3) && IN(pb + 3)) { for (int rep_ = 0; rep_ <= DUP(3); ++rep_) { scan_phase(F, l); if (rep_ < DUP(3) || BOTH(pb + 3)) GRID_BAR(); } }
        if (EN(4) && IN(pb + 4)) { for (int rep_ = 0; rep_ <= DUP(4); ++rep_) { headnorm_phase(F, l); if (rep_ < DUP(4) || BOTH(pb + 4)) GRID_BAR(); } }
        if (EN(5) && IN(pb + 5)) { for (int rep_ = 0; rep_ <= DUP(5); ++rep_) {
            { pg8::Gemm gm{(const pg8::bf16_t*)(F.ws + WS_KA), (const pg8::bf16_t*)(wl + W_WBB), MP, D, D}; pg8::StaticOrder S; S.init(MP, D, F.G, F.bid);
              pg8::EpiGateTmp E{(const pg8::bf16_t*)(F.ws + WS_Z) + ZGB, (float*)(F.ws + WS_HA)};
              pg8::gemm_phase<pg8::EpiGateTmp, pg8::StaticOrder, true, true>(F.lds + RING_OFF, gm, S, E); }
            VM_WAIT(); __syncthreads();
            { pg8::Gemm gm{(const pg8::bf16_t*)(F.ws + WS_QA), (const pg8::bf16_t*)(wl + W_WBA), MP, D, D}; pg8::StaticOrder S; S.init(MP, D, F.G, F.bid);
              pg8::EpiMerge E{(const pg8::bf16_t*)(F.ws + WS_Z) + ZGA, (const float*)(F.ws + WS_HA), (pg8::bf16_t*)(F.ws + WS_QB)};
              pg8::gemm_phase<pg8::EpiMerge, pg8::StaticOrder, true, true>(F.lds + RING_OFF, gm, S, E); }
            if (rep_ < DUP(5) || BOTH(pb + 5)) GRID_BAR();
        } }
        if (EN(6) && IN(pb + 6)) { for (int rep_ = 0; rep_ <= DUP(6); ++rep_) {
            pg8::Gemm gm{(const pg8::bf16_t*)(F.ws + WS_QB), (const pg8::bf16_t*)(wl + W_WO), MP, D, D}; pg8::StaticOrder S; S.init(MP, D, F.G, F.bid);
            pg8::EpiResid E{(float*)(F.ws + WS_X), modl + 2 * D};
            pg8::gemm_phase<pg8::EpiResid, pg8::StaticOrder, true, true>(F.lds + RING_OFF, gm, S, E);
            if (rep_ < DUP(6) || BOTH(pb + 6)) GRID_BAR();
        } }
        if (EN(7) && IN(pb + 7)) { for (int rep_ = 0; rep_ <= DUP(7); ++rep_) { norm_phase(F, F.in[12] + (size_t)l * D, modl, 3 * D, 4 * D); if (rep_ < DUP(7) || BOTH(pb + 7)) GRID_BAR(); } }
        if (EN(8) && IN(pb + 8)) { for (int rep_ = 0; rep_ <= DUP(8); ++rep_) {
            pg8::Gemm gm{(const pg8::bf16_t*)(F.ws + WS_H), (const pg8::bf16_t*)(wl + W_WUP), MP, DFF, D}; pg8::StaticOrder S; S.init(MP, DFF, F.G, F.bid);
            pg8::EpiRelu2 E{(pg8::bf16_t*)(F.ws + WS_Z), DFF};
            pg8::gemm_phase<pg8::EpiRelu2, pg8::StaticOrder, true, true>(F.lds + RING_OFF, gm, S, E);
            if (rep_ < DUP(8) || BOTH(pb + 8)) GRID_BAR();
        } }
        if (EN(9) && IN(pb + 9)) { for (int rep_ = 0; rep_ <= DUP(9); ++rep_) {
            pg8::Gemm gm{(const pg8::bf16_t*)(F.ws + WS_Z), (const pg8::bf16_t*)(wl + W_WDN), MP, D, DFF}; pg8::StaticOrder S; S.init(MP, D, F.G, F.bid);
            pg8::EpiResid E{(float*)(F.ws + WS_X), modl + 5 * D};
            pg8::gemm_phase<pg8::EpiResid, pg8::StaticOrder, true, true>(F.lds + RING_OFF, gm, S, E);
            if (rep_ < DUP(9) || BOTH(pb + 9)) GRID_BAR();
        } }
    }
    if (EN(11) && IN(NPHASES - 1)) final_norm_phase(F);
#undef IN
#undef BOTH
}

extern "C" void kernel_launch(void* const* d_in, const int* in_sizes, int n_in, void* d_out, int out_size, void* d_ws, size_t ws_size, hipStream_t stream) {
    static int grid = 0;
    if (grid == 0) {
        if (n_in != 26 || (size_t)out_size != O_END || ws_size < WS_END) { fprintf(stderr, "kernel_launch: shape mismatch: n_in %d out %d (want %zu) ws %zu (want %zu)\n", n_in, out_size, (size_t)O_END, ws_size, (size_t)WS_END); grid = -1; return; }
        int dev = 0, cus = 0, per_cu = 0;
        if (hipGetDevice(&dev) != hipSuccess || hipDeviceGetAttribute(&cus, hipDeviceAttributeMultiprocessorCount, dev) != hipSuccess) { grid = -1; return; }
        if (hipFuncSetAttribute((const void*)trunk_fwd, hipFuncAttributeMaxDynamicSharedMemorySize, LDS_BYTES) != hipSuccess) { fprintf(stderr, "kernel_launch: hipFuncSetAttribute failed\n"); grid = -1; return; }
        if (hipOccupancyMaxActiveBlocksPerMultiprocessor(&per_cu, (const void*)trunk_fwd, 512, LDS_BYTES) != hipSuccess || per_cu < 1) fprintf(stderr, "kernel_launch: occupancy query says %d\n", per_cu);
        (void)hipGetLastError();
        grid = cus;
    }
    if (grid < 0) return;
    (void)in_sizes;
    if (hipMemsetAsync((char*)d_ws + WS_CTL, 0, CTL_ZERO_BYTES, stream) != hipSuccess) { fprintf(stderr, "kernel_launch: memset failed\n"); return; }
    Args a{};
    for (int i = 0; i < 26; ++i) a.in[i] = (const float*)d_in[i];
    a.out = (float*)d_out; a.ws = (unsigned char*)d_ws;
#if MK_PER_PHASE
    for (int p = 0; p < NPHASES; ++p) { a.ph_lo = p; a.ph_hi = p + 1; hipLaunchKernelGGL(trunk_fwd, dim3(grid), dim3(512), LDS_BYTES, stream, a); }
#else
    a.ph_lo = 0; a.ph_hi = NPHASES;
    hipLaunchKernelGGL(trunk_fwd, dim3(grid), dim3(512), LDS_BYTES, stream, a);
#endif
    const hipError_t le = hipPeekAtLastError();
    if (le != hipSuccess) fprintf(stderr, "kernel_launch: launch failed: %s\n", hipGetErrorName(le));
}
```

Before: 15.43 ms.

## Split-K tail tiles for sample rows, precompute mLSTM gate chains, use fast reciprocals

A new SplitOrder scheduler handles the small sample-row tail separately from the full 256-row tiles. For those tail tiles only the first half of rows is computed, and in the w_o and w_down projections the K dimension is split across extra workgroups whose partial sums go into the residual with atomics. The prep phase adds dedicated blocks that precompute the mLSTM stabiliser and gate cumulative terms per chain into a new workspace buffer, which mlstm_unit then consumes. Sigmoid divisions become rcp intrinsics, and pointer laundering plus epilogue reordering are meant to cut register and scalar overhead. The atomics and the small reduced precision from rcp are the main tradeoffs.

```diff
diff --git a/kernel.hip b/kernel.hip
--- a/kernel.hip
+++ b/kernel.hip
@@ -16,17 +16,34 @@
 __host__ __device__ __forceinline__ void stage_rc(int b, int& R, int& C) { const int st = b / 1024, sb = b % 1024, swz = sb ^ (((sb >> 9) & 1) << 5); R = (st >> 1) * 16 + swz / 64; C = (st & 1) * 32 + (swz % 64) / 2; }
 __host__ __device__ __forceinline__ int perm32(int rho) { const int n = rho >> 4, i = rho & 15; return 8 * (i >> 2) + 4 * n + (i & 3); }
 
-struct Unit { int pm, pn; };
+struct Unit { int pm, pn, k0, nt, half; };
 struct Gemm { const bf16_t* A; const bf16_t* Bt; int M, N, K; };
 
 struct StaticOrder {
     int nM, nN, nwg, G, c;
     __host__ __device__ void init(int M, int N, int G_, int c_) { nM = M / BM; nN = N / BM; nwg = nM * nN; G = G_; c = c_; }
-    __host__ __device__ bool next(int i, Unit& u) const {
+    __host__ __device__ __forceinline__ bool next(int i, Unit& u) const {
         const long L = (long)i * G + c; if (L >= nwg) return false;
         int wgid = (int)L; { const int q = nwg / NXCD, r = nwg % NXCD, xcd = wgid % NXCD, off = wgid / NXCD; wgid = (xcd < r ? xcd * (q + 1) : r * (q + 1) + (xcd - r) * q) + off; }
         const int nig = WGM * nN, gid = wgid / nig, fm = gid * WGM, gsz = (nM - fm) < WGM ? (nM - fm) : WGM;
         u.pm = fm + ((wgid % nig) % gsz); u.pn = (wgid % nig) / gsz; return true;
+    }
+    __device__ __forceinline__ void a_ready(const Unit&) const {}
+    __device__ __forceinline__ void done(const Unit&) const {}
+};
+
+struct SplitOrder {
+    int nM, nN, nwg, G, c, S, ntK;
+    __device__ __forceinline__ void init(int Mfull, int N, int K, int S_, int G_, int c_) { nM = Mfull / BM; nN = N / BM; nwg = nM * nN; G = G_; c = c_; S = S_; ntK = K / BK; }
+    __device__ __forceinline__ bool next(int i, Unit& u) const {
+        const long L = (long)i * G + c; const bool full = L < nwg; const int j = full ? 0 : (int)(L - nwg);
+        if (!full && j >= nN * S) return false;
+        int wgid = full ? (int)L : 0; { const int q = nwg / NXCD, r = nwg % NXCD, xcd = wgid % NXCD, off = wgid / NXCD; wgid = (xcd < r ? xcd * (q + 1) : r * (q + 1) + (xcd - r) * q) + off; }
+        const int nig = WGM * nN, gid = wgid / nig, fm = gid * WGM, gsz = (nM - fm) < WGM ? (nM - fm) : WGM;
+        const int pm_f = fm + ((wgid % nig) % gsz), pn_f = (wgid % nig) / gsz;
+        const int nts = ntK / S;
+        const int pm = full ? pm_f : nM, pn = full ? pn_f : (j % nN), k0 = full ? 0 : (j / nN) * nts, nt = full ? ntK : nts, half = full ? 0 : 1;
+        u = Unit{pm, pn, k0, nt, half}; return true;
     }
     __device__ __forceinline__ void a_ready(const Unit&) const {}
     __device__ __forceinline__ void done(const Unit&) const {}
@@ -38,7 +55,7 @@
 __device__ __forceinline__ void gemm_phase(PG8_LAS unsigned char* lds, const Gemm g, const Sched& S, const Epi& E) {
     int tid_ = threadIdx.x; asm volatile("" : "+v"(tid_));
     const int tid = tid_, wid = __builtin_amdgcn_readfirstlane(tid >> 6), lane = tid & 63, wr = wid >> 2, wc = wid & 3, fr = lane & 15, fq = lane >> 4;
-    const int K = g.K, nt = K / BK;
+    const int K = g.K;
     unsigned voffA[2], voffB[2];
 #pragma unroll
     for (int i = 0; i < 2; ++i) { int R, C; stage_rc(tid * 16 + i * 8192, R, C); const int Rb = Epi::PERM ? ((R & ~31) + perm32(R & 31)) : R;
@@ -72,7 +89,7 @@
 #pragma unroll
                 for (int n = 0; n < 2; ++n) acc[a][b][m][n] = (f32x4){0.f, 0.f, 0.f, 0.f};
     bf16x8 At[4][2], B0[2][2], B1[2][2];
-    const char* cA = (const char*)g.A + (size_t)cur.pm * tstep; const char* cB = (const char*)g.Bt + (size_t)cur.pn * tstep;
+    const char* cA = (const char*)g.A + (size_t)cur.pm * tstep + (size_t)cur.k0 * kstep; const char* cB = (const char*)g.Bt + (size_t)cur.pn * tstep + (size_t)cur.k0 * kstep;
     S.a_ready(cur);
     if constexpr (SP2) {
         PG8_STAGE(PG8_SB(0, 0), cB, voffB); PG8_STAGE(PG8_SB(0, 1), cB + hstep, voffB); PG8_STAGE(PG8_SA(0, 0), cA, voffA); PG8_STAGE(PG8_SA(0, 1), cA + hstep, voffA);
@@ -89,7 +106,8 @@
     }
     for (;;) {
         const bool has_next = S.next(ui + 1, nxt);
-        const char* nA = has_next ? (const char*)g.A + (size_t)nxt.pm * tstep : cA; const char* nB = has_next ? (const char*)g.Bt + (size_t)nxt.pn * tstep : cB;
+        const char* nA = has_next ? (const char*)g.A + (size_t)nxt.pm * tstep + (size_t)nxt.k0 * kstep : cA; const char* nB = has_next ? (const char*)g.Bt + (size_t)nxt.pn * tstep + (size_t)nxt.k0 * kstep : cB;
+        const int nt = cur.nt; const bool fullrows = (cur.half == 0);
         for (int t = 0; t < nt; t += 2) {
             const bool last = (t == nt - 2);
             const char* a1 = cA + (size_t)(t + 1) * kstep;
@@ -100,28 +118,28 @@
             PG8_LDB(B0, 0, 0); PG8_LDB(B1, 0, 1); PG8_SCHED; PG8_LDA(At, 0, 0); PG8_STAGE(PG8_SA(1, 1), a1 + hstep, voffA);
             PG8_WAIT_V(8); PG8_WAIT_L(0); PG8_BAR; PG8_MMA(0, 0, At, B0); PG8_MMA(0, 1, At, B1); PG8_BAR; PG8_SCHED;
             PG8_LDA(At, 0, 1); PG8_STAGE(PG8_SB(0, 0), b2, voffB); PG8_STAGE(PG8_SB(0, 1), b2 + hstep, voffB); PG8_STAGE(PG8_SA(0, 0), a2, voffA);
-            PG8_WAIT_V(8); PG8_WAIT_L(0); PG8_BAR; PG8_MMA(1, 0, At, B0); PG8_MMA(1, 1, At, B1); PG8_BAR; PG8_SCHED;
+            PG8_WAIT_V(8); PG8_WAIT_L(0); PG8_BAR; if (fullrows) { PG8_MMA(1, 0, At, B0); PG8_MMA(1, 1, At, B1); } PG8_BAR; PG8_SCHED;
             PG8_LDB(B0, 1, 0); PG8_LDB(B1, 1, 1); PG8_SCHED; PG8_LDA(At, 1, 0); PG8_STAGE(PG8_SA(0, 1), a2 + hstep, voffA);
             PG8_WAIT_V(8); PG8_WAIT_L(0); PG8_BAR; PG8_MMA(0, 0, At, B0); PG8_MMA(0, 1, At, B1); PG8_BAR; PG8_SCHED;
             PG8_LDA(At, 1, 1); PG8_STAGE(PG8_SB(1, 0), b3, voffB); PG8_STAGE(PG8_SB(1, 1), b3 + hstep, voffB); PG8_STAGE(PG8_SA(1, 0), a3, voffA);
-            PG8_WAIT_V(8); PG8_WAIT_L(0); PG8_BAR; PG8_MMA(1, 0, At, B0); PG8_MMA(1, 1, At, B1); PG8_BAR; PG8_SCHED;
+            PG8_WAIT_V(8); PG8_WAIT_L(0); PG8_BAR; if (fullrows) { PG8_MMA(1, 0, At, B0); PG8_MMA(1, 1, At, B1); } PG8_BAR; PG8_SCHED;
             } else {
             PG8_LDB(B0, 0, 0); PG8_SCHED; PG8_LDA(At, 0, 0); PG8_STAGE(PG8_SA(1, 1), a1 + hstep, voffA);
             PG8_WAIT_L(8); PG8_BAR; PG8_WAIT_L(0); PG8_MMA(0, 0, At, B0); PG8_BAR; PG8_SCHED;
             PG8_LDB(B1, 0, 1); PG8_STAGE(PG8_SB(0, 0), b2, voffB);
             PG8_BAR; PG8_WAIT_L(0); PG8_MMA(0, 1, At, B1); PG8_BAR;
             PG8_LDA(At, 0, 1); PG8_STAGE(PG8_SA(0, 0), a2, voffA);
-            PG8_BAR; PG8_WAIT_L(0); PG8_MMA(1, 0, At, B0); PG8_BAR; PG8_SCHED;
+            PG8_BAR; PG8_WAIT_L(0); if (fullrows) PG8_MMA(1, 0, At, B0); PG8_BAR; PG8_SCHED;
             PG8_STAGE(PG8_SB(0, 1), b2 + hstep, voffB);
-            PG8_WAIT_V(6); PG8_BAR; PG8_MMA(1, 1, At, B1); PG8_BAR;
+            PG8_WAIT_V(6); PG8_BAR; if (fullrows) PG8_MMA(1, 1, At, B1); PG8_BAR;
             PG8_LDB(B0, 1, 0); PG8_SCHED; PG8_LDA(At, 1, 0); PG8_STAGE(PG8_SA(0, 1), a2 + hstep, voffA);
             PG8_WAIT_L(8); PG8_BAR; PG8_WAIT_L(0); PG8_MMA(0, 0, At, B0); PG8_BAR; PG8_SCHED;
             PG8_LDB(B1, 1, 1); PG8_STAGE(PG8_SB(1, 0), b3, voffB);
             PG8_BAR; PG8_WAIT_L(0); PG8_MMA(0, 1, At, B1); PG8_BAR;
             PG8_LDA(At, 1, 1); PG8_STAGE(PG8_SA(1, 0), a3, voffA);
-            PG8_BAR; PG8_WAIT_L(0); PG8_MMA(1, 0, At, B0); PG8_BAR; PG8_SCHED;
+            PG8_BAR; PG8_WAIT_L(0); if (fullrows) PG8_MMA(1, 0, At, B0); PG8_BAR; PG8_SCHED;
             PG8_STAGE(PG8_SB(1, 1), b3 + hstep, voffB);
-            PG8_WAIT_V(6); PG8_BAR; PG8_MMA(1, 1, At, B1); PG8_BAR;
+            PG8_WAIT_V(6); PG8_BAR; if (fullrows) PG8_MMA(1, 1, At, B1); PG8_BAR;
             }
         }
         if constexpr (ALIGN_EPI) { if (wr == 0) PG8_BAR; }
@@ -169,7 +187,7 @@
 
 __device__ __forceinline__ int row_batch(int r) { int b = r < MPR ? (r >> 12) : 4 + ((r - MPR) >> 4); return b > 11 ? 11 : b; }
 __device__ __forceinline__ float bf2f(unsigned short b) { return __uint_as_float(((unsigned)b) << 16); }
-__device__ __forceinline__ float sigm(float x) { return 1.0f / (1.0f + __expf(-x)); }
+__device__ __forceinline__ float sigm(float x) { return __builtin_amdgcn_rcpf(1.0f + __expf(-x)); }
 
 namespace pg8 {
 __device__ __forceinline__ void unpack8(const u32x4 w, float (&f)[8]) {
@@ -181,21 +199,19 @@
     bf16_t* Z; const float* bias; float* G;
     __device__ __forceinline__ void operator()(const f32x4 (&acc)[2][2][4][2], const Unit& u, int wr, int wc, int fr, int fq) const {
         const int row0 = u.pm * BM + wr * 64 + fr, col0 = u.pn * BM + wc * 32 + 8 * fq;
-        f32x4 bv[2][2];
-#pragma unroll
-        for (int bj = 0; bj < 2; ++bj)
-#pragma unroll
-            for (int n = 0; n < 2; ++n) bv[bj][n] = *(const f32x4*)(bias + col0 + bj * HALF + 4 * n);
         const bool gates = (u.pn == 80) && (wc == 0) && (fq < 2);
 #pragma unroll
-        for (int ai = 0; ai < 2; ++ai)
-#pragma unroll
-            for (int m = 0; m < 4; ++m) { const int row = row0 + ai * HALF + m * 16; bf16_t* rowp = Z + (size_t)row * NINP + col0;
-#pragma unroll
-                for (int bj = 0; bj < 2; ++bj) { const f32x4 v0 = acc[ai][bj][m][0] + bv[bj][0], v1 = acc[ai][bj][m][1] + bv[bj][1];
+        for (int bj = 0; bj < 2; ++bj) {
+            const f32x4 b0 = *(const f32x4*)(bias + col0 + bj * HALF), b1 = *(const f32x4*)(bias + col0 + bj * HALF + 4);
+#pragma unroll
+            for (int ai = 0; ai < 2; ++ai)
+#pragma unroll
+                for (int m = 0; m < 4; ++m) { const int row = row0 + ai * HALF + m * 16; bf16_t* rowp = Z + (size_t)row * NINP + col0;
+                    const f32x4 v0 = acc[ai][bj][m][0] + b0, v1 = acc[ai][bj][m][1] + b1;
                     u32x4 w; w.x = cvt_pk_bf16(v0[0], v0[1]); w.y = cvt_pk_bf16(v0[2], v0[3]); w.z = cvt_pk_bf16(v1[0], v1[1]); w.w = cvt_pk_bf16(v1[2], v1[3]);
                     *(u32x4*)(rowp + bj * HALF) = w;
-                    if (bj == 0 && gates) { float* gp = G + (size_t)row * 16 + 8 * fq; *(f32x4*)gp = v0; *(f32x4*)(gp + 4) = v1; } } }
+                    if (bj == 0 && gates) { float* gp = G + (size_t)row * 16 + 8 * fq; *(f32x4*)gp = v0; *(f32x4*)(gp + 4) = v1; } }
+        }
     }
 };
 struct EpiGateTmp {
@@ -245,7 +261,11 @@
 #pragma unroll
                 for (int bj = 0; bj < 2; ++bj)
 #pragma unroll
-                    for (int n = 0; n < 2; ++n) { const int o = bj * HALF + n * 16; const f32x4 gv = *(const f32x4*)(gp + o), xv = *(const f32x4*)(xp + o); *(f32x4*)(xp + o) = xv + gv * acc[ai][bj][m][n]; }
+                    for (int n = 0; n < 2; ++n) { const int o = bj * HALF + n * 16; const f32x4 gv = *(const f32x4*)(gp + o);
+                        if (!u.half) { const f32x4 xv = *(const f32x4*)(xp + o); *(f32x4*)(xp + o) = xv + gv * acc[ai][bj][m][n]; }
+                        else if (ai == 0) { const f32x4 d = gv * acc[ai][bj][m][n];
+#pragma unroll
+                            for (int e = 0; e < 4; ++e) __hip_atomic_fetch_add(xp + o + e, d[e], __ATOMIC_RELAXED, __HIP_MEMORY_SCOPE_AGENT); } }
                 asm volatile("" ::: "memory"); }
     }
 };
@@ -286,7 +306,8 @@
 constexpr size_t WS_KB = 1741 * MiB;
 constexpr size_t WS_HA = 1806 * MiB;
 constexpr size_t WS_HB = 1936 * MiB;
-constexpr size_t WS_END = 2066 * MiB;
+constexpr size_t WS_GP = 2066 * MiB;
+constexpr size_t WS_END = 2072 * MiB;
 static_assert((size_t)NINP * D * 2 <= 81 * MiB && (size_t)MP * NINP * 2 <= (WS_QA - WS_Z) && (size_t)MP * D * 2 == 65 * MiB && WS_W + 4 * W_LAYER <= WS_X, "ws map");
 constexpr int CW_BAR = 4096;
 
@@ -324,6 +345,7 @@
     for (int o = 1; o < 64; o <<= 1) v += __shfl_xor(v, o);
     return v;
 }
+DI unsigned cvtpk(float lo, float hi) { unsigned r; asm volatile("v_cvt_pk_bf16_f32 %0, %1, %2" : "=v"(r) : "v"(lo), "v"(hi)); return r; }
 DI float logsig(float x) { return fminf(x, 0.f) - __logf(1.0f + __expf(-fabsf(x))); }
 #define XB_TMO      128
 #define XB_XCNT(j)  (256  + 64 * (j))
@@ -340,6 +362,7 @@
 #define XB_SPIN(cond, bar) do { unsigned _sp = 0; while (cond) { __builtin_amdgcn_s_sleep(1); \
     if ((++_sp & 255u) == 0u) { if (xb_ld(&(bar)[XB_TMO])) break; if (_sp > XB_SPIN_CAP) { atomicAdd(&(bar)[XB_TMO], 1u); break; } } } } while (0)
 
+__device__ __forceinline__ bool xb_tid0() { int t = threadIdx.x; asm volatile("" : "+v"(t)); return t == 0; }
 struct XcdBarrier {
     unsigned* bar; unsigned x;
     volatile LAS unsigned* st;
@@ -347,7 +370,7 @@
 
 __device__ __forceinline__ XcdBarrier xcd_barrier_post(unsigned* bar, volatile LAS unsigned* st) {
     XcdBarrier b; b.bar = bar; b.x = xb_xcc_id(); b.st = st;
-    if (threadIdx.x == 0) (void)xb_add(&bar[XB_XCNT(b.x)], 1u);
+    if (xb_tid0()) (void)xb_add(&bar[XB_XCNT(b.x)], 1u);
     return b;
 }
 __device__ __forceinline__ void xcd_barrier_complete(unsigned* bar, unsigned x, unsigned& nloc, unsigned& nx) {
@@ -367,7 +390,7 @@
 __device__ __forceinline__ void xcd_barrier(const XcdBarrier& b) {
     asm volatile("s_waitcnt vmcnt(0)" ::: "memory");
     __syncthreads();
-    if (threadIdx.x == 0) {
+    if (xb_tid0()) {
         unsigned* bar = b.bar;
         __builtin_amdgcn_s_waitcnt(0);
         unsigned nloc = b.st[0], nx = b.st[1];
@@ -517,8 +540,35 @@
     bf16* QA = (bf16*)(F.ws + WS_QA); bf16* KA = (bf16*)(F.ws + WS_KA); bf16* QB = (bf16*)(F.ws + WS_QB); bf16* KB = (bf16*)(F.ws + WS_KB);
     float* E1 = (float*)(F.ws + WS_E1); float* E2 = (float*)(F.ws + WS_E2);
     const float* LB = (const float*)(F.ws + WS_LB) + l * 2048;
-    constexpr int NCONV = M / 16, NHG = NCHUNKS * 8;
-    for (int it = F.bid; it < NCONV + NHG; it += F.G) {
+    constexpr int NGC = 12, NCONV = M / 16, NHG = NCHUNKS * 8;
+    const float* G = (const float*)(F.ws + WS_G); float* GP = (float*)(F.ws + WS_GP);
+    const bool chainblk = F.bid < NGC && F.G > 2 * NGC;
+    const int it_step = F.G > 2 * NGC ? (chainblk ? NGC + NCONV + NHG : F.G - NGC) : F.G;
+    for (int it0 = F.bid; it0 < NGC + NCONV + NHG; it0 += it_step) {
+        if (it0 < NGC) {
+            const int chain = it0 * 8 + F.wave, lane = F.lane;
+            const bool sample = chain >= 32; const int cc = sample ? chain - 32 : chain, b = cc >> 3, h = cc & 7;
+            const int row0 = sample ? MPR + b * SSEQ : b * SEQ, nchunk = sample ? 1 : SEQ / 64, Tv = sample ? SSEQ : 64;
+            float m_prev = sample ? F.in[5][((size_t)l * NSB + b) * 8 + h] : 0.f;
+            for (int c = 0; c < nchunk; ++c) {
+                const int r0 = row0 + 64 * c;
+                const float igv = lane < Tv ? G[(size_t)(r0 + lane) * 16 + h] : -1e30f; const float lfv = lane < Tv ? logsig(G[(size_t)(r0 + lane) * 16 + 8 + h]) : 0.f;
+                float bc = lfv;
+#pragma unroll
+                for (int o = 1; o < 64; o <<= 1) { const float y = __shfl_up(bc, o); if (lane >= o) bc += y; }
+                float gm = igv - bc;
+#pragma unroll
+                for (int o = 1; o < 64; o <<= 1) { const float y = __shfl_up(gm, o); if (lane >= o) gm = fmaxf(gm, y); }
+                const float mt = bc + fmaxf(gm, m_prev);
+                const float winter = __expf(bc + m_prev - mt), enm = __expf(-mt);
+                const float m_last = __shfl(mt, 63), b_last = __shfl(bc, 63);
+                const float wlast = __expf(b_last - bc + igv - m_last);
+                if (lane < Tv) { float* gp = GP + ((size_t)(r0 + lane) * 8 + h) * 8; *(f32x4*)gp = (f32x4){bc - mt, igv - bc, winter, enm}; *(f32x4*)(gp + 4) = (f32x4){wlast, mt, 0.f, 0.f}; }
+                m_prev = m_last;
+            }
+            continue;
+        }
+        const int it = it0 - NGC;
         if (it < NCONV) {
             const int r0 = it * 16, c0 = 8 * F.tid; const bool sample = r0 >= MPR;
             const int t0 = sample ? 0 : (r0 & (SEQ - 1)); const int bs = sample ? (r0 - MPR) >> 4 : (r0 >> 12);
@@ -567,7 +617,7 @@
             float bc[32]; float run = 0.f;
 #pragma unroll
             for (int i = 0; i < 32; ++i) { const int t = 32 * hf + i;
-                if (t < Tv) { const float fb = fminf(fmaxf(bf2f(*(const LAS unsigned short*)(FBs + t * 512 + d * 2)), -30.f), 30.f); const float f = lb + oml / (1.0f + __expf(-fb)); run += fmaxf(__logf(f), -60.0f); }
+                if (t < Tv) { const float fb = fminf(fmaxf(bf2f(*(const LAS unsigned short*)(FBs + t * 512 + d * 2)), -30.f), 30.f); const float f = lb + oml * __builtin_amdgcn_rcpf(1.0f + __expf(-fb)); run += fmaxf(__logf(f), -60.0f); }
                 bc[i] = run; }
             if (hf == 0) xch[d] = run;
             __syncthreads();
@@ -576,7 +626,7 @@
 #pragma unroll
             for (int i = 0; i < 32; ++i) { const int t = 32 * hf + i;
                 if (t < Tv) { const float fb = fminf(fmaxf(bf2f(*(const LAS unsigned short*)(FBs + t * 512 + d * 2)), -30.f), 30.f), qv = bf2f(*(const LAS unsigned short*)(QBs + t * 512 + d * 2));
-                    const float e = __expf(-fb), s = 1.0f / (1.0f + e), bt = base + bc[i];
+                    const float e = __expf(-fb), s = __builtin_amdgcn_rcpf(1.0f + e), bt = base + bc[i];
                     const float q = qv * sigm(qv) * __expf(bt - bR), k = oml * e * s * __expf(bR - bt);
                     *(LAS unsigned short*)(QBs + t * 512 + d * 2) = (unsigned short)f2bf(q); *(LAS unsigned short*)(FBs + t * 512 + d * 2) = (unsigned short)f2bf(k); } }
             __syncthreads();
@@ -631,9 +681,10 @@
     for (int j = 0; j < 8; ++j) r[j] = (short)p[j * (ldb / 2)];
     return r;
 }
+#define LBAR() do { asm volatile("s_waitcnt lgkmcnt(0)" ::: "memory"); __builtin_amdgcn_s_barrier(); asm volatile("" ::: "memory"); } while (0)
 #define MFMA16(a, b, c) __builtin_amdgcn_mfma_f32_16x16x32_bf16((a), (b), (c), 0, 0, 0)
 
-DI void mlstm_unit(LAS unsigned char* lds, const bf16* QA, const bf16* KA, const bf16* Z, const float* G, bf16* HA,
+DI void mlstm_unit(LAS unsigned char* lds, const bf16* QA, const bf16* KA, const bf16* Z, const float* GP, bf16* HA,
                    int row0, int nchunk, int Tv, int h, int vs, const float* C0, const float* n0, const float* m0p, float* Cout, float* nout, float* mout) {
     int tid_ = threadIdx.x; asm volatile("" : "+v"(tid_));
     const int tid = tid_, lane = tid & 63, W = __builtin_amdgcn_readfirstlane(tid >> 6), g = lane >> 4, li = lane & 15;
@@ -651,40 +702,33 @@
     float m_prev = m0p ? *m0p : 0.f;
     for (int i = tid; i < 16 * 72; i += 512) { const int rr = 64 + i / 72, cc = i % 72;
         *(LAS unsigned short*)(VT + rr * LVB + cc * 2) = (rr == 64 && cc < 64) ? (unsigned short)0x3F80 : (unsigned short)0; *(LAS unsigned short*)(VW + rr * LVB + cc * 2) = 0; }
-    u32x4 pq[4], pk[4], pv; float pig, pfg;
+    u32x4 pq[4], pk[4], pv; f32x4 pg0, pg1;
 #define ML_PREFETCH(c) do { const int r0_ = row0 + 64 * (c); \
         _Pragma("unroll") for (int i = 0; i < 4; ++i) { const int idx = tid + 512 * i, rr = idx >> 5, sg = idx & 31; \
             if (rr < Tv) { pq[i] = *(const GAS u32x4*)(QA + (size_t)(r0_ + rr) * D + 256 * h + 8 * sg); pk[i] = *(const GAS u32x4*)(KA + (size_t)(r0_ + rr) * D + 256 * h + 8 * sg); } \
             else { pq[i] = (u32x4){0u, 0u, 0u, 0u}; pk[i] = (u32x4){0u, 0u, 0u, 0u}; } } \
         { const int rr = tid >> 3, sg = tid & 7; pv = rr < Tv ? *(const GAS u32x4*)(Z + (size_t)(r0_ + rr) * NINP + ZVA + 256 * h + 64 * vs + 8 * sg) : (u32x4){0u, 0u, 0u, 0u}; } \
-        pig = lane < Tv ? G[(size_t)(r0_ + lane) * 16 + h] : -1e30f; pfg = lane < Tv ? G[(size_t)(r0_ + lane) * 16 + 8 + h] : 0.f; } while (0)
+        if (lane < Tv) { const float* gp_ = GP + ((size_t)(r0_ + lane) * 8 + h) * 8; pg0 = *(const GAS f32x4*)gp_; pg1 = *(const GAS f32x4*)(gp_ + 4); } \
+        else { pg0 = (f32x4){0.f, -1e30f, 0.f, 1.f}; pg1 = (f32x4){0.f, 0.f, 0.f, 0.f}; } } while (0)
     ML_PREFETCH(0);
     for (int c = 0; c < nchunk; ++c) {
         const int r0 = row0 + 64 * c;
-        const float igv = pig; const float lfv = lane < Tv ? logsig(pfg) : 0.f;
-        float bc = lfv;
-#pragma unroll
-        for (int o = 1; o < 64; o <<= 1) { const float y = __shfl_up(bc, o); if (lane >= o) bc += y; }
-        float gm = igv - bc;
-#pragma unroll
-        for (int o = 1; o < 64; o <<= 1) { const float y = __shfl_up(gm, o); if (lane >= o) gm = fmaxf(gm, y); }
-        const float mt = bc + fmaxf(gm, m_prev);
-        const float winter = __expf(bc + m_prev - mt), enm = __expf(-mt);
-        const float m_last = __shfl(mt, 63), b_last = __shfl(bc, 63);
-        const float wlast = __expf(b_last - bc + igv - m_last);
-        const float decay = __shfl(winter, 63);
+        const float gx = pg0[0], gy = pg0[1], winter = pg0[2], enm = pg0[3], wlast = pg1[0];
+        const float m_last = __shfl(pg1[1], Tv - 1), decay = __shfl(winter, Tv - 1);
 #pragma unroll
         for (int i = 0; i < 4; ++i) { const int idx = tid + 512 * i, rr = idx >> 5, sg = idx & 31; *(LAS u32x4*)(Qs + rr * LQB + sg * 16) = pq[i]; *(LAS u32x4*)(Ks + rr * LQB + sg * 16) = pk[i]; }
         { const int rr = tid >> 3, sg = tid & 7; const float wl = __shfl(wlast, rr); float vv[8]; pg8::unpack8(pv, vv);
 #pragma unroll
-          for (int j = 0; j < 8; ++j) { *(LAS unsigned short*)(VT + (8 * sg + j) * LVB + rr * 2) = (unsigned short)f2bf(vv[j]); *(LAS unsigned short*)(VW + (8 * sg + j) * LVB + rr * 2) = (unsigned short)f2bf(vv[j] * wl); } }
-        if (W == 0) *(LAS unsigned short*)(VW + 64 * LVB + lane * 2) = (unsigned short)f2bf(wlast);
+          for (int j = 0; j < 8; j += 2) { const unsigned raw = (j == 0 ? pv.x : j == 2 ? pv.y : j == 4 ? pv.z : pv.w), sc = cvtpk(vv[j] * wl, vv[j + 1] * wl);
+            *(LAS unsigned short*)(VT + (8 * sg + j) * LVB + rr * 2) = (unsigned short)(raw & 0xffffu); *(LAS unsigned short*)(VT + (8 * sg + j + 1) * LVB + rr * 2) = (unsigned short)(raw >> 16);
+            *(LAS unsigned short*)(VW + (8 * sg + j) * LVB + rr * 2) = (unsigned short)(sc & 0xffffu); *(LAS unsigned short*)(VW + (8 * sg + j + 1) * LVB + rr * 2) = (unsigned short)(sc >> 16); } }
+        if (W == 0) *(LAS unsigned short*)(VW + 64 * LVB + lane * 2) = (unsigned short)(cvtpk(wlast, wlast) & 0xffffu);
 #pragma unroll
         for (int di = 0; di < 2; ++di)
 #pragma unroll
-            for (int vi = 0; vi < 5; ++vi) { u32x2 w; w.x = pk2(cacc[di][vi][0], cacc[di][vi][1]); w.y = pk2(cacc[di][vi][2], cacc[di][vi][3]);
+            for (int vi = 0; vi < 5; ++vi) { u32x2 w; w.x = cvtpk(cacc[di][vi][0], cacc[di][vi][1]); w.y = cvtpk(cacc[di][vi][2], cacc[di][vi][3]);
                 *(LAS u32x2*)(CTs + (16 * vi + li) * LQB + (16 * (2 * W + di) + 4 * g) * 2) = w; }
-        __syncthreads();
+        LBAR();
         if (c + 1 < nchunk) ML_PREFETCH(c + 1);
         {
             const int tt = W & 3, sh = W >> 2;
@@ -693,15 +737,15 @@
             for (int kk = 0; kk < 8; ++kk) { const bf16x8 bq = frag(Qs, 16 * tt + li, LQB, 64 * kk + 16 * g);
 #pragma unroll
                 for (int i = 0; i < 2; ++i) { const bf16x8 ak = frag(Ks, 16 * (2 * sh + i) + li, LQB, 64 * kk + 16 * g); sacc[i] = MFMA16(ak, bq, sacc[i]); } }
-            const int t = 16 * tt + li; const float bt = __shfl(bc, t), mtt = __shfl(mt, t);
+            const int t = 16 * tt + li; const float xt = __shfl(gx, t);
 #pragma unroll
             for (int i = 0; i < 2; ++i) { float p[4];
 #pragma unroll
-                for (int r = 0; r < 4; ++r) { const int s = 16 * (2 * sh + i) + 4 * g + r; const float bs = __shfl(bc, s), igs = __shfl(igv, s);
-                    p[r] = (s <= t) ? sacc[i][r] * __expf(bt - bs + igs - mtt) : 0.f; }
-                u32x2 w; w.x = pk2(p[0], p[1]); w.y = pk2(p[2], p[3]); *(LAS u32x2*)(Ps + t * LVB + (16 * (2 * sh + i) + 4 * g) * 2) = w; }
-        }
-        __syncthreads();
+                for (int r = 0; r < 4; ++r) { const int s = 16 * (2 * sh + i) + 4 * g + r; const float ys = __shfl(gy, s);
+                    p[r] = (s <= t) ? sacc[i][r] * __expf(xt + ys) : 0.f; }
+                u32x2 w; w.x = cvtpk(p[0], p[1]); w.y = cvtpk(p[2], p[3]); *(LAS u32x2*)(Ps + t * LVB + (16 * (2 * sh + i) + 4 * g) * 2) = w; }
+        }
+        LBAR();
         {
             const int tt = W & 3, vh = W >> 2; const int vt0 = 2 * vh, vt1 = 2 * vh + 1;
             f32x4 a1[3], a2[3];
@@ -717,8 +761,9 @@
                 a2[2] = MFMA16(aq, frag(CTs, 64 + li, LQB, 64 * kk + 16 * g), a2[2]); }
 #pragma unroll
             for (int r = 0; r < 4; ++r) { const int t = 16 * tt + 4 * g + r; const float wi = __shfl(winter, t), en = __shfl(enm, t);
-                const float o2 = a1[2][r] + wi * a2[2][r]; const float qn = __shfl(o2, lane & 48); const float inv = 1.0f / fmaxf(fabsf(qn), en);
-                *(LAS unsigned short*)(Hs + t * LVB + (16 * vt0 + li) * 2) = (unsigned short)f2bf((a1[0][r] + wi * a2[0][r]) * inv); *(LAS unsigned short*)(Hs + t * LVB + (16 * vt1 + li) * 2) = (unsigned short)f2bf((a1[1][r] + wi * a2[1][r]) * inv); }
+                const float o2 = a1[2][r] + wi * a2[2][r]; const float qn = __shfl(o2, lane & 48); const float inv = __builtin_amdgcn_rcpf(fmaxf(fabsf(qn), en));
+                const unsigned hw = cvtpk((a1[0][r] + wi * a2[0][r]) * inv, (a1[1][r] + wi * a2[1][r]) * inv);
+                *(LAS unsigned short*)(Hs + t * LVB + (16 * vt0 + li) * 2) = (unsigned short)(hw & 0xffffu); *(LAS unsigned short*)(Hs + t * LVB + (16 * vt1 + li) * 2) = (unsigned short)(hw >> 16); }
         }
 #pragma unroll
         for (int di = 0; di < 2; ++di)
@@ -733,7 +778,7 @@
 #pragma unroll
                 for (int di = 0; di < 2; ++di) cacc[di][vi] = MFMA16(ak[di], bv, cacc[di][vi]); } }
         m_prev = m_last;
-        __syncthreads();
+        LBAR();
         { const int rr = tid >> 3, sg = tid & 7; if (rr < Tv) *(GAS u32x4*)(HA + (size_t)(r0 + rr) * D + 256 * h + 64 * vs + 8 * sg) = *(const LAS u32x4*)(Hs + rr * LVB + sg * 16); }
     }
 #undef ML_PREFETCH
@@ -777,8 +822,8 @@
 #pragma unroll
           for (int j = 0; j < 8; ++j) *(LAS unsigned short*)(VT + (8 * sg + j) * LVB + rr * 2) = (unsigned short)((j & 1) ? (wv[j >> 1] >> 16) : (wv[j >> 1] & 0xffffu)); }
 #pragma unroll
-        for (int vi = 0; vi < 4; ++vi) { u32x2 w; w.x = pk2(smid[vi][0], smid[vi][1]); w.y = pk2(smid[vi][2], smid[vi][3]); *(LAS u32x2*)(STs + (16 * vi + li) * LHB + (16 * W + 4 * g) * 2) = w; }
-        __syncthreads();
+        for (int vi = 0; vi < 4; ++vi) { u32x2 w; w.x = cvtpk(smid[vi][0], smid[vi][1]); w.y = cvtpk(smid[vi][2], smid[vi][3]); *(LAS u32x2*)(STs + (16 * vi + li) * LHB + (16 * W + 4 * g) * 2) = w; }
+        LBAR();
         if (c + 1 < nchunk) HG_PREFETCH(c + 1);
         {
             const int tt = W & 3, sh = W >> 2;
@@ -792,9 +837,9 @@
             for (int i = 0; i < 2; ++i) { float p[4];
 #pragma unroll
                 for (int r = 0; r < 4; ++r) { const int s = 16 * (2 * sh + i) + 4 * g + r; p[r] = (s <= t) ? a[i][r] : 0.f; }
-                u32x2 w; w.x = pk2(p[0], p[1]); w.y = pk2(p[2], p[3]); *(LAS u32x2*)(Ps + t * LVB + (16 * (2 * sh + i) + 4 * g) * 2) = w; }
-        }
-        __syncthreads();
+                u32x2 w; w.x = cvtpk(p[0], p[1]); w.y = cvtpk(p[2], p[3]); *(LAS u32x2*)(Ps + t * LVB + (16 * (2 * sh + i) + 4 * g) * 2) = w; }
+        }
+        LBAR();
         {
             const int tt = W & 3, vh = W >> 2;
             f32x4 o[2] = {{0.f, 0.f, 0.f, 0.f}, {0.f, 0.f, 0.f, 0.f}};
@@ -808,7 +853,7 @@
                 for (int i = 0; i < 2; ++i) o[i] = MFMA16(aq, frag(STs, 16 * (2 * vh + i) + li, LHB, 64 * kk + 16 * g), o[i]); }
 #pragma unroll
             for (int r = 0; r < 4; ++r) { const int t = 16 * tt + 4 * g + r;
-                *(LAS unsigned short*)(Hs + t * LVB + (16 * (2 * vh) + li) * 2) = (unsigned short)f2bf(o[0][r]); *(LAS unsigned short*)(Hs + t * LVB + (16 * (2 * vh + 1) + li) * 2) = (unsigned short)f2bf(o[1][r]); }
+                const unsigned hw = cvtpk(o[0][r], o[1][r]); *(LAS unsigned short*)(Hs + t * LVB + (16 * (2 * vh) + li) * 2) = (unsigned short)(hw & 0xffffu); *(LAS unsigned short*)(Hs + t * LVB + (16 * (2 * vh + 1) + li) * 2) = (unsigned short)(hw >> 16); }
         }
 #pragma unroll
         for (int vi = 0; vi < 4; ++vi) sacc[vi] = smid[vi];
@@ -818,7 +863,7 @@
             for (int vi = 0; vi < 4; ++vi) sacc[vi] = MFMA16(ak, frag(VT, 16 * vi + li, LVB, 64 * kk + 16 * g), sacc[vi]); }
 #pragma unroll
         for (int vi = 0; vi < 4; ++vi) sacc[vi] = sacc[vi] * e2;
-        __syncthreads();
+        LBAR();
         { const int rr = tid >> 3, sg = tid & 7; if (rr < Tv) *(GAS u32x4*)(HB + (size_t)(r0 + rr) * D + 128 * h + 64 * vs + 8 * sg) = *(const LAS u32x4*)(Hs + rr * LVB + sg * 16); }
     }
 #undef HG_PREFETCH
@@ -831,7 +876,7 @@
 DI void scan_phase(const Ctx& F, int l) {
     const bf16* Z = (const bf16*)(F.ws + WS_Z);
     const bf16* QA = (const bf16*)(F.ws + WS_QA); const bf16* KA = (const bf16*)(F.ws + WS_KA); const bf16* QB = (const bf16*)(F.ws + WS_QB); const bf16* KB = (const bf16*)(F.ws + WS_KB);
-    const float* G = (const float*)(F.ws + WS_G); const float* E1 = (const float*)(F.ws + WS_E1); const float* E2 = (const float*)(F.ws + WS_E2);
+    const float* GP = (const float*)(F.ws + WS_GP); const float* E1 = (const float*)(F.ws + WS_E1); const float* E2 = (const float*)(F.ws + WS_E2);
     bf16* HA = (bf16*)(F.ws + WS_HA); bf16* HB = (bf16*)(F.ws + WS_HB);
     for (int u = F.bid; u < 768; u += F.G) {
         int type, idx, sample;
@@ -843,7 +888,7 @@
             const size_t so = sample ? (size_t)l * NSB + b : (size_t)l * NB + b;
             const float* C0 = sample ? F.in[3] + (so * 8 + h) * 65536 : nullptr; const float* n0 = sample ? F.in[4] + (so * 8 + h) * 256 : nullptr; const float* m0 = sample ? F.in[5] + so * 8 + h : nullptr;
             float* Co = F.out + (sample ? O_CS : O_CP) + (so * 8 + h) * 65536; float* no = F.out + (sample ? O_NS : O_NP) + (so * 8 + h) * 256; float* mo = F.out + (sample ? O_MS : O_MP) + so * 8 + h;
-            mlstm_unit(F.lds, QA, KA, Z, G, HA, sample ? MPR + b * SSEQ : b * SEQ, sample ? 1 : SEQ / 64, sample ? SSEQ : 64, h, vs, C0, n0, m0, Co, no, mo);
+            mlstm_unit(F.lds, QA, KA, Z, GP, HA, sample ? MPR + b * SSEQ : b * SEQ, sample ? 1 : SEQ / 64, sample ? SSEQ : 64, h, vs, C0, n0, m0, Co, no, mo);
         } else {
             const int b = idx >> 5, h = (idx >> 1) & 15, vs = idx & 1;
             const size_t so = sample ? (size_t)l * NSB + b : (size_t)l * NB + b;
@@ -873,6 +918,7 @@
     XcdBarrier bar = xcd_barrier_post((unsigned*)(ctl + CW_BAR), MISC + 8);
 #define GRID_BAR() xcd_barrier(bar)
 #endif
+#define LAUNDER() do { unsigned char* w_ = args.ws; float* o_ = args.out; int b_ = blockIdx.x, g_ = gridDim.x; asm volatile("" : "+s"(w_), "+s"(o_), "+s"(b_), "+s"(g_)); F.ws = w_; F.out = o_; F.bid = b_; F.G = g_; } while (0)
     const int lo = args.ph_lo, hi = args.ph_hi;
 #ifndef PH_MASK
 #define PH_MASK 0xFFFFu
@@ -884,49 +930,50 @@
 #endif
 #define DUP(j) ((int)((DUP_MASK >> (j)) & 1u))
 #define BOTH(k) (IN(k) && IN((k) + 1))
-    if (EN(10) && IN(0)) { for (int rep_ = 0; rep_ <= DUP(10); ++rep_) { p0_prologue(F); if (rep_ < DUP(10) || BOTH(0)) GRID_BAR(); } }
+    if (EN(10) && IN(0)) { for (int rep_ = 0; rep_ <= DUP(10); ++rep_) { LAUNDER(); p0_prologue(F); if (rep_ < DUP(10) || BOTH(0)) GRID_BAR(); } }
     for (int l = 0; l < DEPTH; ++l) {
         const int pb = 1 + NPH_LAYER * l;
         { int t_ = threadIdx.x; asm volatile("" : "+v"(t_)); F.tid = t_; F.lane = t_ & 63; F.wave = __builtin_amdgcn_readfirstlane(t_ >> 6); }
+        { unsigned char* w_ = args.ws; float* o_ = args.out; asm volatile("" : "+s"(w_), "+s"(o_)); F.ws = w_; F.out = o_; }
         unsigned char* wl = F.ws + WS_W + (size_t)l * W_LAYER;
         const float* modl = (const float*)(F.ws + WS_MOD) + (size_t)l * 12 * MODW;
-        if (EN(0) && IN(pb + 0)) { for (int rep_ = 0; rep_ <= DUP(0); ++rep_) { norm_phase(F, F.in[11] + (size_t)l * D, modl, 0, D); if (rep_ < DUP(0) || BOTH(pb + 0)) GRID_BAR(); } }
-        if (EN(1) && IN(pb + 1)) { for (int rep_ = 0; rep_ <= DUP(1); ++rep_) {
-            pg8::Gemm gm{(const pg8::bf16_t*)(F.ws + WS_H), (const pg8::bf16_t*)(wl + W_WIN), MP, NINP, D}; pg8::StaticOrder S; S.init(MP, NINP, F.G, F.bid);
+        if (EN(0) && IN(pb + 0)) { for (int rep_ = 0; rep_ <= DUP(0); ++rep_) { LAUNDER(); norm_phase(F, F.in[11] + (size_t)l * D, modl, 0, D); if (rep_ < DUP(0) || BOTH(pb + 0)) GRID_BAR(); } }
+        if (EN(1) && IN(pb + 1)) { for (int rep_ = 0; rep_ <= DUP(1); ++rep_) { LAUNDER();
+            pg8::Gemm gm{(const pg8::bf16_t*)(F.ws + WS_H), (const pg8::bf16_t*)(wl + W_WIN), MP, NINP, D}; pg8::SplitOrder S; S.init(MPR, NINP, D, 1, F.G, F.bid);
             pg8::EpiZ E{(pg8::bf16_t*)(F.ws + WS_Z), (const float*)(F.ws + WS_BIN) + (size_t)l * NINP, (float*)(F.ws + WS_G)};
-            pg8::gemm_phase<pg8::EpiZ, pg8::StaticOrder, true, true>(F.lds + RING_OFF, gm, S, E);
+            pg8::gemm_phase<pg8::EpiZ, pg8::SplitOrder, true, true>(F.lds + RING_OFF, gm, S, E);
             if (rep_ < DUP(1) || BOTH(pb + 1)) GRID_BAR();
         } }
-        if (EN(2) && IN(pb + 2)) { for (int rep_ = 0; rep_ <= DUP(2); ++rep_) { prep_phase(F, l); if (rep_ < DUP(2) || BOTH(pb + 2)) GRID_BAR(); } }
-        if (EN(3) && IN(pb + 3)) { for (int rep_ = 0; rep_ <= DUP(3); ++rep_) { scan_phase(F, l); if (rep_ < DUP(3) || BOTH(pb + 3)) GRID_BAR(); } }
-        if (EN(4) && IN(pb + 4)) { for (int rep_ = 0; rep_ <= DUP(4); ++rep_) { headnorm_phase(F, l); if (rep_ < DUP(4) || BOTH(pb + 4)) GRID_BAR(); } }
-        if (EN(5) && IN(pb + 5)) { for (int rep_ = 0; rep_ <= DUP(5); ++rep_) {
-            { pg8::Gemm gm{(const pg8::bf16_t*)(F.ws + WS_KA), (const pg8::bf16_t*)(wl + W_WBB), MP, D, D}; pg8::StaticOrder S; S.init(MP, D, F.G, F.bid);
+        if (EN(2) && IN(pb + 2)) { for (int rep_ = 0; rep_ <= DUP(2); ++rep_) { LAUNDER(); prep_phase(F, l); if (rep_ < DUP(2) || BOTH(pb + 2)) GRID_BAR(); } }
+        if (EN(3) && IN(pb + 3)) { for (int rep_ = 0; rep_ <= DUP(3); ++rep_) { LAUNDER(); scan_phase(F, l); if (rep_ < DUP(3) || BOTH(pb + 3)) GRID_BAR(); } }
+        if (EN(4) && IN(pb + 4)) { for (int rep_ = 0; rep_ <= DUP(4); ++rep_) { LAUNDER(); headnorm_phase(F, l); if (rep_ < DUP(4) || BOTH(pb + 4)) GRID_BAR(); } }
+        if (EN(5) && IN(pb + 5)) { for (int rep_ = 0; rep_ <= DUP(5); ++rep_) { LAUNDER();
+            { pg8::Gemm gm{(const pg8::bf16_t*)(F.ws + WS_KA), (const pg8::bf16_t*)(wl + W_WBB), MP, D, D}; pg8::SplitOrder S; S.init(MPR, D, D, 1, F.G, F.bid);
               pg8::EpiGateTmp E{(const pg8::bf16_t*)(F.ws + WS_Z) + ZGB, (float*)(F.ws + WS_HA)};
-              pg8::gemm_phase<pg8::EpiGateTmp, pg8::StaticOrder, true, true>(F.lds + RING_OFF, gm, S, E); }
+              pg8::gemm_phase<pg8::EpiGateTmp, pg8::SplitOrder, true, true>(F.lds + RING_OFF, gm, S, E); }
             VM_WAIT(); __syncthreads();
-            { pg8::Gemm gm{(const pg8::bf16_t*)(F.ws + WS_QA), (const pg8::bf16_t*)(wl + W_WBA), MP, D, D}; pg8::StaticOrder S; S.init(MP, D, F.G, F.bid);
+            { pg8::Gemm gm{(const pg8::bf16_t*)(F.ws + WS_QA), (const pg8::bf16_t*)(wl + W_WBA), MP, D, D}; pg8::SplitOrder S; S.init(MPR, D, D, 1, F.G, F.bid);
               pg8::EpiMerge E{(const pg8::bf16_t*)(F.ws + WS_Z) + ZGA, (const float*)(F.ws + WS_HA), (pg8::bf16_t*)(F.ws + WS_QB)};
-              pg8::gemm_phase<pg8::EpiMerge, pg8::StaticOrder, true, true>(F.lds + RING_OFF, gm, S, E); }
+              pg8::gemm_phase<pg8::EpiMerge, pg8::SplitOrder, true, true>(F.lds + RING_OFF, gm, S, E); }
             if (rep_ < DUP(5) || BOTH(pb + 5)) GRID_BAR();
         } }
-        if (EN(6) && IN(pb + 6)) { for (int rep_ = 0; rep_ <= DUP(6); ++rep_) {
-            pg8::Gemm gm{(const pg8::bf16_t*)(F.ws + WS_QB), (const pg8::bf16_t*)(wl + W_WO), MP, D, D}; pg8::StaticOrder S; S.init(MP, D, F.G, F.bid);
+        if (EN(6) && IN(pb + 6)) { for (int rep_ = 0; rep_ <= DUP(6); ++rep_) { LAUNDER();
+            pg8::Gemm gm{(const pg8::bf16_t*)(F.ws + WS_QB), (const pg8::bf16_t*)(wl + W_WO), MP, D, D}; pg8::SplitOrder S; S.init(MPR, D, D, 4, F.G, F.bid);
             pg8::EpiResid E{(float*)(F.ws + WS_X), modl + 2 * D};
-            pg8::gemm_phase<pg8::EpiResid, pg8::StaticOrder, true, true>(F.lds + RING_OFF, gm, S, E);
+            pg8::gemm_phase<pg8::EpiResid, pg8::SplitOrder, true, true>(F.lds + RING_OFF, gm, S, E);
             if (rep_ < DUP(6) || BOTH(pb + 6)) GRID_BAR();
         } }
-        if (EN(7) && IN(pb + 7)) { for (int rep_ = 0; rep_ <= DUP(7); ++rep_) { norm_phase(F, F.in[12] + (size_t)l * D, modl, 3 * D, 4 * D); if (rep_ < DUP(7) || BOTH(pb + 7)) GRID_BAR(); } }
-        if (EN(8) && IN(pb + 8)) { for (int rep_ = 0; rep_ <= DUP(8); ++rep_) {
-            pg8::Gemm gm{(const pg8::bf16_t*)(F.ws + WS_H), (const pg8::bf16_t*)(wl + W_WUP), MP, DFF, D}; pg8::StaticOrder S; S.init(MP, DFF, F.G, F.bid);
+        if (EN(7) && IN(pb + 7)) { for (int rep_ = 0; rep_ <= DUP(7); ++rep_) { LAUNDER(); norm_phase(F, F.in[12] + (size_t)l * D, modl, 3 * D, 4 * D); if (rep_ < DUP(7) || BOTH(pb + 7)) GRID_BAR(); } }
+        if (EN(8) && IN(pb + 8)) { for (int rep_ = 0; rep_ <= DUP(8); ++rep_) { LAUNDER();
+            pg8::Gemm gm{(const pg8::bf16_t*)(F.ws + WS_H), (const pg8::bf16_t*)(wl + W_WUP), MP, DFF, D}; pg8::SplitOrder S; S.init(MPR, DFF, D, 1, F.G, F.bid);
             pg8::EpiRelu2 E{(pg8::bf16_t*)(F.ws + WS_Z), DFF};
-            pg8::gemm_phase<pg8::EpiRelu2, pg8::StaticOrder, true, true>(F.lds + RING_OFF, gm, S, E);
+            pg8::gemm_phase<pg8::EpiRelu2, pg8::SplitOrder, true, true>(F.lds + RING_OFF, gm, S, E);
             if (rep_ < DUP(8) || BOTH(pb + 8)) GRID_BAR();
         } }
-        if (EN(9) && IN(pb + 9)) { for (int rep_ = 0; rep_ <= DUP(9); ++rep_) {
-            pg8::Gemm gm{(const pg8::bf16_t*)(F.ws + WS_Z), (const pg8::bf16_t*)(wl + W_WDN), MP, D, DFF}; pg8::StaticOrder S; S.init(MP, D, F.G, F.bid);
+        if (EN(9) && IN(pb + 9)) { for (int rep_ = 0; rep_ <= DUP(9); ++rep_) { LAUNDER();
+            pg8::Gemm gm{(const pg8::bf16_t*)(F.ws + WS_Z), (const pg8::bf16_t*)(wl + W_WDN), MP, D, DFF}; pg8::SplitOrder S; S.init(MPR, D, DFF, 16, F.G, F.bid);
             pg8::EpiResid E{(float*)(F.ws + WS_X), modl + 5 * D};
-            pg8::gemm_phase<pg8::EpiResid, pg8::StaticOrder, true, true>(F.lds + RING_OFF, gm, S, E);
+            pg8::gemm_phase<pg8::EpiResid, pg8::SplitOrder, true, true>(F.lds + RING_OFF, gm, S, E);
             if (rep_ < DUP(9) || BOTH(pb + 9)) GRID_BAR();
         } }
     }
```

Result: faster. 14.73 ms (-4.5%).
